# Optimization experiments

Measured on AMD Instinct MI355X. Metric: run time of the kernel, lower is better.

The kernel has to match this reference:

```python
"""One inference step (DEPTH layers) of a hybrid decoder trunk serving a prompt group and a sample group with the same weights.

Trunk: even layers = parallel head groups of a multi-scale causal pooling mixer (A) and a chunked causal spatial-gating MLP (B) behind one combined input projection and one output projection; odd layers = short gated convolution mixer (C). Every mixer branch carries its own SiLU gate path (Mamba-style widening, no separate channel mixer). Every layer then cross-attends (4 heads) into 256 memory tokens. Pre-RMSNorm, plain residual adds, final RMSNorm. No positional encoding (all mixers are position-aware by construction).

Inputs:
  x_prompt    (BATCH, SEQ, D_MODEL)          prompt tokens, positions 0..SEQ-1
  x_sample    (DEC_BATCH, DEC_SEQ, D_MODEL)  new tokens at positions PAST_LEN..PAST_LEN+DEC_SEQ-1
  mem_prompt  (BATCH, N_MEM, D_MODEL)        memory tokens of the prompt group
  state_pool  (N_EVEN, DEC_BATCH, POOL_CTX, W_A)   last 15 pooling-input rows per even layer
  state_conv  (N_ODD, DEC_BATCH, CONV_CTX, W_C)    last 2 convolution-input rows per odd layer
  cache_mem_k (DEPTH, DEC_BATCH, N_MEM, XA_HEADS, XA_HD)  memory keys per layer
  cache_mem_v (DEPTH, DEC_BATCH, N_MEM, XA_HEADS, XA_HD)  memory values per layer
  followed by the weights.
N_EVEN = (DEPTH + 1) // 2, N_ODD = DEPTH // 2.

Output tuple:
  y_prompt          (BATCH, SEQ, D_MODEL)
  y_sample          (DEC_BATCH, DEC_SEQ, D_MODEL)
  new_pool_prompt   (N_EVEN, BATCH, POOL_CTX, W_A)
  new_pool_sample   (N_EVEN, DEC_BATCH, POOL_CTX, W_A)
  new_conv_prompt   (N_ODD, BATCH, CONV_CTX, W_C)
  new_conv_sample   (N_ODD, DEC_BATCH, CONV_CTX, W_C)
  new_sgu_v_sample  (N_EVEN, DEC_BATCH, DEC_SEQ, W_B)   normalised v rows opening the new 128-chunk
  new_mem_k_prompt  (DEPTH, BATCH, N_MEM, XA_HEADS, XA_HD)
  new_mem_v_prompt  (DEPTH, BATCH, N_MEM, XA_HEADS, XA_HD)
"""
import jax, jax.numpy as jnp
from jax import lax

D_MODEL = 1024
BATCH = 8
SEQ = 2048
DEPTH = 4
DEC_BATCH = 128
DEC_SEQ = 1
PAST_LEN = 16384

W_A = D_MODEL
W_B = D_MODEL
W_C = 2 * D_MODEL
POOL_WINDOWS = (2, 4, 8, 16)
POOL_GROUPS = 4
POOL_GW = W_A // POOL_GROUPS
POOL_CTX = 15
SGU_GROUPS = 4
SGU_GW = W_B // SGU_GROUPS
CHUNK = 128
CONV_WIDTH = 3
CONV_CTX = CONV_WIDTH - 1
N_MEM = 256
XA_HEADS = 4
XA_HD = D_MODEL // XA_HEADS
EPS = 1e-6


def rms_norm(x, g):
    xf = x.astype(jnp.float32)
    y = xf * lax.rsqrt(jnp.mean(xf * xf, axis=-1, keepdims=True) + EPS)
    return (y * g.astype(jnp.float32)).astype(x.dtype)


def causal_multi_pool(ext, n_new, pos0):
    """ext: (b, POOL_CTX + n_new, W_A), context rows then new rows.
    Returns trailing-window mean minus the token for the n_new rows, per channel group."""
    n_ctx = ext.shape[1] - n_new
    cs = jnp.cumsum(ext.astype(jnp.float32), axis=1)
    cs = jnp.pad(cs, ((0, 0), (1, 0), (0, 0)))
    pos = pos0 + jnp.arange(n_new)
    outs = []
    for g, w in enumerate(POOL_WINDOWS):
        sl = slice(g * POOL_GW, (g + 1) * POOL_GW)
        hi = cs[:, n_ctx + 1:n_ctx + 1 + n_new, sl]
        lo = cs[:, n_ctx + 1 - w:n_ctx + 1 - w + n_new, sl]
        cnt = jnp.minimum(pos + 1, w).astype(jnp.float32)[None, :, None]
        outs.append((hi - lo) / cnt)
    mean = jnp.concatenate(outs, axis=-1)
    return (mean - ext[:, n_ctx:].astype(jnp.float32)).astype(ext.dtype)


def chunk_spatial_mix(v, w_s, b_s):
    """v: (b, L, W_B); sequence starts on a chunk boundary. Causal per-chunk position mixing per head group."""
    b, L, _ = v.shape
    n_chunks = -(-L // CHUNK)
    lp = n_chunks * CHUNK
    vp = jnp.pad(v, ((0, 0), (0, lp - L), (0, 0))).reshape(b, n_chunks, CHUNK, SGU_GROUPS, SGU_GW)
    mask = jnp.tril(jnp.ones((CHUNK, CHUNK), dtype=bool))
    w = jnp.where(mask[None], w_s, jnp.zeros_like(w_s))
    mixed = jnp.einsum('gts,bnsgc->bntgc', w, vp) + b_s.T[None, None, :, :, None]
    return mixed.reshape(b, lp, W_B)[:, :L]


def pool_sgu_mixer(h, pool_buf, pos0, w_in, pool_maps, pool_scale, sgu_w, sgu_b, sgu_g, w_out):
    """h: (b, L, D). Returns mixer output, new pooling buffer, normalised v rows."""
    b, L, _ = h.shape
    z = h @ w_in
    xa = z[..., :W_A]
    ga = z[..., W_A:2 * W_A]
    u = z[..., 2 * W_A:2 * W_A + W_B]
    v = z[..., 2 * W_A + W_B:2 * W_A + 2 * W_B]
    gb = z[..., 2 * W_A + 2 * W_B:]
    ext = jnp.concatenate([pool_buf, xa], axis=1)
    pooled = causal_multi_pool(ext, L, pos0).reshape(b, L, POOL_GROUPS, POOL_GW)
    ya = jnp.einsum('blgc,gcd->blgd', pooled, pool_maps).reshape(b, L, W_A) * pool_scale
    ya = ya * jax.nn.silu(ga)
    vn = rms_norm(v, sgu_g)
    yb = u * chunk_spatial_mix(vn, sgu_w, sgu_b) * jax.nn.silu(gb)
    out = jnp.concatenate([ya, yb], axis=-1) @ w_out
    return out, ext[:, -POOL_CTX:], vn


def short_conv_mixer(h, conv_buf, w_in, conv_w, w_out):
    """h: (b, L, D). y = W_out(B * conv3(C * x) * silu(g))."""
    L = h.shape[1]
    z = h @ w_in
    bg = z[..., :W_C]
    cg = z[..., W_C:2 * W_C]
    xc = z[..., 2 * W_C:3 * W_C]
    g = z[..., 3 * W_C:]
    ext = jnp.concatenate([conv_buf, cg * xc], axis=1)
    y = conv_w[0] * ext[:, 0:L] + conv_w[1] * ext[:, 1:L + 1] + conv_w[2] * ext[:, 2:L + 2]
    out = (bg * y * jax.nn.silu(g)) @ w_out
    return out, ext[:, -CONV_CTX:]


def memory_kv(mem, g, w_k, w_v):
    b, m, _ = mem.shape
    mn = rms_norm(mem, g)
    k = (mn @ w_k).reshape(b, m, XA_HEADS, XA_HD)
    v = (mn @ w_v).reshape(b, m, XA_HEADS, XA_HD)
    return k, v


def cross_attend(h, k, v, w_q, w_o):
    b, L, _ = h.shape
    q = (h @ w_q).reshape(b, L, XA_HEADS, XA_HD)
    s = jnp.einsum('blhd,bmhd->bhlm', q, k).astype(jnp.float32) * (XA_HD ** -0.5)
    p = jax.nn.softmax(s, axis=-1).astype(v.dtype)
    o = jnp.einsum('bhlm,bmhd->blhd', p, v).reshape(b, L, D_MODEL)
    return o @ w_o


def setup_inputs(seed: int = 0) -> dict:
    key = jax.random.key(seed)
    ks = jax.random.split(key, 26)
    n_even = (DEPTH + 1) // 2
    n_odd = DEPTH // 2

    def nrm(k, shape, scale=1.0):
        return jax.random.normal(k, shape, jnp.float32) * scale

    return {
        "x_prompt": nrm(ks[0], (BATCH, SEQ, D_MODEL)),
        "x_sample": nrm(ks[1], (DEC_BATCH, DEC_SEQ, D_MODEL)),
        "mem_prompt": nrm(ks[2], (BATCH, N_MEM, D_MODEL)),
        "state_pool": nrm(ks[3], (n_even, DEC_BATCH, POOL_CTX, W_A)),
        "state_conv": nrm(ks[4], (n_odd, DEC_BATCH, CONV_CTX, W_C)),
        "cache_mem_k": nrm(ks[5], (DEPTH, DEC_BATCH, N_MEM, XA_HEADS, XA_HD)),
        "cache_mem_v": nrm(ks[6], (DEPTH, DEC_BATCH, N_MEM, XA_HEADS, XA_HD)),
        "norm_mix_g": 1.0 + nrm(ks[7], (DEPTH, D_MODEL), 0.05),
        "norm_xattn_g": 1.0 + nrm(ks[8], (DEPTH, D_MODEL), 0.05),
        "norm_mem_g": 1.0 + nrm(ks[9], (DEPTH, D_MODEL), 0.05),
        "w_in_ab": nrm(ks[10], (n_even, D_MODEL, 2 * W_A + 3 * W_B), D_MODEL ** -0.5),
        "pool_maps": nrm(ks[11], (n_even, POOL_GROUPS, POOL_GW, POOL_GW), POOL_GW ** -0.5),
        "pool_scale": 0.5 + nrm(ks[12], (n_even, W_A), 0.05),
        "sgu_w": nrm(ks[13], (n_even, SGU_GROUPS, CHUNK, CHUNK), CHUNK ** -0.5),
        "sgu_b": 1.0 + nrm(ks[14], (n_even, SGU_GROUPS, CHUNK), 0.1),
        "sgu_g": 1.0 + nrm(ks[15], (n_even, W_B), 0.05),
        "w_out_ab": nrm(ks[16], (n_even, W_A + W_B, D_MODEL), (W_A + W_B) ** -0.5),
        "w_in_c": nrm(ks[17], (n_odd, D_MODEL, 4 * W_C), D_MODEL ** -0.5),
        "conv_w": nrm(ks[18], (n_odd, CONV_WIDTH, W_C), CONV_WIDTH ** -0.5),
        "w_out_c": nrm(ks[19], (n_odd, W_C, D_MODEL), W_C ** -0.5),
        "w_q": nrm(ks[20], (DEPTH, D_MODEL, D_MODEL), D_MODEL ** -0.5),
        "w_k": nrm(ks[21], (DEPTH, D_MODEL, D_MODEL), D_MODEL ** -0.5),
        "w_v": nrm(ks[22], (DEPTH, D_MODEL, D_MODEL), D_MODEL ** -0.5),
        "w_o": nrm(ks[23], (DEPTH, D_MODEL, D_MODEL), D_MODEL ** -0.5),
        "norm_final_g": 1.0 + nrm(ks[24], (D_MODEL,), 0.05),
    }


def reference(x_prompt, x_sample, mem_prompt, state_pool, state_conv, cache_mem_k, cache_mem_v,
              norm_mix_g, norm_xattn_g, norm_mem_g, w_in_ab, pool_maps, pool_scale, sgu_w, sgu_b,
              sgu_g, w_out_ab, w_in_c, conv_w, w_out_c, w_q, w_k, w_v, w_o, norm_final_g):
    bp = x_prompt.shape[0]
    xp, xs = x_prompt, x_sample
    pool_p, pool_s, conv_p, conv_s, vrows_s, mem_k_p, mem_v_p = [], [], [], [], [], [], []
    for i in range(DEPTH):
        j = i // 2
        hp = rms_norm(xp, norm_mix_g[i])
        hs = rms_norm(xs, norm_mix_g[i])
        if i % 2 == 0:
            prm = (w_in_ab[j], pool_maps[j], pool_scale[j], sgu_w[j], sgu_b[j], sgu_g[j], w_out_ab[j])
            zero_buf = jnp.zeros((bp, POOL_CTX, W_A), xp.dtype)
            op, buf_p, _ = pool_sgu_mixer(hp, zero_buf, 0, *prm)
            os_, buf_s, v_s = pool_sgu_mixer(hs, state_pool[j], PAST_LEN, *prm)
            pool_p.append(buf_p)
            pool_s.append(buf_s)
            vrows_s.append(v_s)
        else:
            zero_buf = jnp.zeros((bp, CONV_CTX, W_C), xp.dtype)
            op, buf_p = short_conv_mixer(hp, zero_buf, w_in_c[j], conv_w[j], w_out_c[j])
            os_, buf_s = short_conv_mixer(hs, state_conv[j], w_in_c[j], conv_w[j], w_out_c[j])
            conv_p.append(buf_p)
            conv_s.append(buf_s)
        xp = xp + op
        xs = xs + os_
        kp, vp = memory_kv(mem_prompt, norm_mem_g[i], w_k[i], w_v[i])
        mem_k_p.append(kp)
        mem_v_p.append(vp)
        xp = xp + cross_attend(rms_norm(xp, norm_xattn_g[i]), kp, vp, w_q[i], w_o[i])
        xs = xs + cross_attend(rms_norm(xs, norm_xattn_g[i]), cache_mem_k[i], cache_mem_v[i], w_q[i], w_o[i])
    y_prompt = rms_norm(xp, norm_final_g)
    y_sample = rms_norm(xs, norm_final_g)
    return (y_prompt, y_sample, jnp.stack(pool_p), jnp.stack(pool_s), jnp.stack(conv_p), jnp.stack(conv_s),
            jnp.stack(vrows_s), jnp.stack(mem_k_p), jnp.stack(mem_v_p))
```

## Files before the change

### kernel.hip

```cpp
#include <hip/hip_runtime.h>
#include <cstdio>
#include <cstdint>
#ifndef REP_MASK
#define REP_MASK 0
#endif
namespace pg8 {
#define PG8_LAS __attribute__((address_space(3)))
typedef unsigned short bf16_t;
typedef short bf16x8 __attribute__((ext_vector_type(8)));
typedef float f32x4 __attribute__((ext_vector_type(4)));
typedef unsigned u32x4 __attribute__((ext_vector_type(4)));
constexpr int BM = 256, BK = 64, HALF = 128, HTB = HALF * BK * 2  , STAGE_BYTES = 8 * HTB, NXCD = 8, WGM = 8;

__host__ __device__ __forceinline__ int lds_byte(int r, int c) { const int st = (r >> 4) * 2 + (c >> 5), rr = r & 15, cc = c & 31, ob = rr * 64 + cc * 2; return st * 1024 + (ob ^ (((ob >> 9) & 1) << 5)); }
__host__ __device__ __forceinline__ void stage_rc(int b, int& R, int& C) { const int st = b / 1024, sb = b % 1024, swz = sb ^ (((sb >> 9) & 1) << 5); R = (st >> 1) * 16 + swz / 64; C = (st & 1) * 32 + (swz % 64) / 2; }
__host__ __device__ __forceinline__ int perm32(int rho) { const int n = rho >> 4, i = rho & 15; return 8 * (i >> 2) + 4 * n + (i & 3); }

struct Unit { int pm, pn; };
struct Gemm { const bf16_t* A; const bf16_t* Bt; int M, N, K; };

struct StaticOrder {
    int nM, nN, nwg, G, c;
    __host__ __device__ __forceinline__ void init(int M, int N, int G_, int c_) { nM = M / BM; nN = N / BM; nwg = nM * nN; G = G_; c = c_; }
    __host__ __device__ __forceinline__ bool next(int i, Unit& u) const {
        const long L = (long)i * G + c; if (L >= nwg) return false;
        int wgid = (int)L; { const int q = nwg / NXCD, r = nwg % NXCD, xcd = wgid % NXCD, off = wgid / NXCD; wgid = (xcd < r ? xcd * (q + 1) : r * (q + 1) + (xcd - r) * q) + off; }
        const int nig = WGM * nN, gid = wgid / nig, fm = gid * WGM, gsz = (nM - fm) < WGM ? (nM - fm) : WGM;
        u.pm = fm + ((wgid % nig) % gsz); u.pn = (wgid % nig) / gsz; return true;
    }
    __device__ __forceinline__ void a_ready(const Unit&) const {}
    __device__ __forceinline__ void done(const Unit&) const {}
};

__device__ __forceinline__ unsigned cvt_pk_bf16(float lo, float hi) { unsigned r; asm volatile("v_cvt_pk_bf16_f32 %0, %1, %2" : "=v"(r) : "v"(lo), "v"(hi)); return r; }
template <class Epi, class Sched, bool ALIGN_EPI = false, bool SP2 = false>
__device__ __forceinline__ void gemm_phase(PG8_LAS unsigned char* lds, const Gemm g, const Sched& S, const Epi& E) {
    int tid_ = threadIdx.x; asm volatile("" : "+v"(tid_));
    const int tid = tid_, wid = __builtin_amdgcn_readfirstlane(tid >> 6), lane = tid & 63, wr = wid >> 2, wc = wid & 3, fr = lane & 15, fq = lane >> 4;
    const int K = g.K, nt = K / BK;
    unsigned voffA[2], voffB[2];
#pragma unroll
    for (int i = 0; i < 2; ++i) { int R, C; stage_rc(tid * 16 + i * 8192, R, C); const int Rb = Epi::PERM ? ((R & ~31) + perm32(R & 31)) : R;
        voffA[i] = (unsigned)(R * K + C) * 2u; voffB[i] = (unsigned)(Rb * K + C) * 2u; }
    const size_t kstep = (size_t)(BK * 2);
    const size_t hstep = (size_t)HALF * K * 2;
    const size_t tstep = 2 * hstep;
    const unsigned ldsw = (unsigned)wid * 1024u;
    const int aoff = lds_byte(wr * 64 + fr, fq * 8), boff = lds_byte(wc * 32 + fr, fq * 8);
#define PG8_SA(b, h) (((b) * 2 + (h)) * HTB)
#define PG8_SB(b, h) ((4 + (b) * 2 + (h)) * HTB)
#define PG8_STAGE(bufoff, gbase, voff) do { _Pragma("unroll") for (int _i = 0; _i < 2; ++_i) \
        __builtin_amdgcn_global_load_lds((const unsigned*)((const char*)(gbase) + (voff)[_i]), (PG8_LAS unsigned*)(lds + (bufoff) + ldsw + _i * 8192), 16, 0, 0); } while (0)
#define PG8_LDA(dst, b, h) do { _Pragma("unroll") for (int m = 0; m < 4; ++m) _Pragma("unroll") for (int k = 0; k < 2; ++k) dst[m][k] = *(const PG8_LAS bf16x8*)(lds + PG8_SA(b, h) + aoff + m * 2048 + k * 1024); } while (0)
#define PG8_LDB(dst, b, h) do { _Pragma("unroll") for (int n = 0; n < 2; ++n) _Pragma("unroll") for (int k = 0; k < 2; ++k) dst[n][k] = *(const PG8_LAS bf16x8*)(lds + PG8_SB(b, h) + boff + n * 2048 + k * 1024); } while (0)
#define PG8_MMA(ai, bj, At, Bt) do { __builtin_amdgcn_s_setprio(1); _Pragma("unroll") for (int m = 0; m < 4; ++m) _Pragma("unroll") for (int n = 0; n < 2; ++n) _Pragma("unroll") for (int k = 0; k < 2; ++k) \
        acc[ai][bj][m][n] = __builtin_amdgcn_mfma_f32_16x16x32_bf16(Bt[n][k], At[m][k], acc[ai][bj][m][n], 0, 0, 0); __builtin_amdgcn_s_setprio(0); } while (0)
#define PG8_WAIT_V(n) asm volatile("s_waitcnt vmcnt(" #n ")" ::: "memory")
#define PG8_WAIT_L(n) asm volatile("s_waitcnt lgkmcnt(" #n ")" ::: "memory")
#define PG8_BAR __builtin_amdgcn_s_barrier()
#define PG8_SCHED __builtin_amdgcn_sched_barrier(0)
    Unit cur, nxt; int ui = 0;
    if (!S.next(0, cur)) return;
    f32x4 acc[2][2][4][2];
#pragma unroll
    for (int a = 0; a < 2; ++a)
#pragma unroll
        for (int b = 0; b < 2; ++b)
#pragma unroll
            for (int m = 0; m < 4; ++m)
#pragma unroll
                for (int n = 0; n < 2; ++n) acc[a][b][m][n] = (f32x4){0.f, 0.f, 0.f, 0.f};
    bf16x8 At[4][2], B0[2][2], B1[2][2];
    const char* cA = (const char*)g.A + (size_t)cur.pm * tstep; const char* cB = (const char*)g.Bt + (size_t)cur.pn * tstep;
    S.a_ready(cur);
    if constexpr (SP2) {
        PG8_STAGE(PG8_SB(0, 0), cB, voffB); PG8_STAGE(PG8_SB(0, 1), cB + hstep, voffB); PG8_STAGE(PG8_SA(0, 0), cA, voffA); PG8_STAGE(PG8_SA(0, 1), cA + hstep, voffA);
        if (wr == 1) PG8_BAR;
        PG8_WAIT_V(2); PG8_BAR;
        PG8_STAGE(PG8_SB(1, 0), cB + kstep, voffB); PG8_STAGE(PG8_SA(1, 0), cA + kstep, voffA); PG8_STAGE(PG8_SB(1, 1), cB + hstep + kstep, voffB);
        PG8_WAIT_V(6); PG8_BAR;
    } else {
        PG8_STAGE(PG8_SB(0, 0), cB, voffB); PG8_STAGE(PG8_SA(0, 0), cA, voffA); PG8_STAGE(PG8_SB(0, 1), cB + hstep, voffB); PG8_STAGE(PG8_SA(0, 1), cA + hstep, voffA);
        if (wr == 1) PG8_BAR;
        PG8_WAIT_V(4); PG8_BAR;
        PG8_STAGE(PG8_SB(1, 0), cB + kstep, voffB); PG8_STAGE(PG8_SA(1, 0), cA + kstep, voffA); PG8_STAGE(PG8_SB(1, 1), cB + hstep + kstep, voffB);
        PG8_WAIT_V(6); PG8_BAR;
    }
    for (;;) {
        const bool has_next = S.next(ui + 1, nxt);
        const char* nA = has_next ? (const char*)g.A + (size_t)nxt.pm * tstep : cA; const char* nB = has_next ? (const char*)g.Bt + (size_t)nxt.pn * tstep : cB;
        for (int t = 0; t < nt; t += 2) {
            const bool last = (t == nt - 2);
            const char* a1 = cA + (size_t)(t + 1) * kstep;
            const char* a2 = last ? nA : cA + (size_t)(t + 2) * kstep; const char* b2 = last ? nB : cB + (size_t)(t + 2) * kstep;
            const char* a3 = a2 + kstep; const char* b3 = b2 + kstep;
            if (last && has_next) S.a_ready(nxt);
            if constexpr (SP2) {
            PG8_LDB(B0, 0, 0); PG8_LDB(B1, 0, 1); PG8_SCHED; PG8_LDA(At, 0, 0); PG8_STAGE(PG8_SA(1, 1), a1 + hstep, voffA);
            PG8_WAIT_V(8); PG8_WAIT_L(0); PG8_BAR; PG8_MMA(0, 0, At, B0); PG8_MMA(0, 1, At, B1); PG8_BAR; PG8_SCHED;
            PG8_LDA(At, 0, 1); PG8_STAGE(PG8_SB(0, 0), b2, voffB); PG8_STAGE(PG8_SB(0, 1), b2 + hstep, voffB); PG8_STAGE(PG8_SA(0, 0), a2, voffA);
            PG8_WAIT_V(8); PG8_WAIT_L(0); PG8_BAR; PG8_MMA(1, 0, At, B0); PG8_MMA(1, 1, At, B1); PG8_BAR; PG8_SCHED;
            PG8_LDB(B0, 1, 0); PG8_LDB(B1, 1, 1); PG8_SCHED; PG8_LDA(At, 1, 0); PG8_STAGE(PG8_SA(0, 1), a2 + hstep, voffA);
            PG8_WAIT_V(8); PG8_WAIT_L(0); PG8_BAR; PG8_MMA(0, 0, At, B0); PG8_MMA(0, 1, At, B1); PG8_BAR; PG8_SCHED;
            PG8_LDA(At, 1, 1); PG8_STAGE(PG8_SB(1, 0), b3, voffB); PG8_STAGE(PG8_SB(1, 1), b3 + hstep, voffB); PG8_STAGE(PG8_SA(1, 0), a3, voffA);
            PG8_WAIT_V(8); PG8_WAIT_L(0); PG8_BAR; PG8_MMA(1, 0, At, B0); PG8_MMA(1, 1, At, B1); PG8_BAR; PG8_SCHED;
            } else {
            PG8_LDB(B0, 0, 0); PG8_SCHED; PG8_LDA(At, 0, 0); PG8_STAGE(PG8_SA(1, 1), a1 + hstep, voffA);
            PG8_WAIT_L(8); PG8_BAR; PG8_WAIT_L(0); PG8_MMA(0, 0, At, B0); PG8_BAR; PG8_SCHED;
            PG8_LDB(B1, 0, 1); PG8_STAGE(PG8_SB(0, 0), b2, voffB);
            PG8_BAR; PG8_WAIT_L(0); PG8_MMA(0, 1, At, B1); PG8_BAR;
            PG8_LDA(At, 0, 1); PG8_STAGE(PG8_SA(0, 0), a2, voffA);
            PG8_BAR; PG8_WAIT_L(0); PG8_MMA(1, 0, At, B0); PG8_BAR; PG8_SCHED;
            PG8_STAGE(PG8_SB(0, 1), b2 + hstep, voffB);
            PG8_WAIT_V(6); PG8_BAR; PG8_MMA(1, 1, At, B1); PG8_BAR;
            PG8_LDB(B0, 1, 0); PG8_SCHED; PG8_LDA(At, 1, 0); PG8_STAGE(PG8_SA(0, 1), a2 + hstep, voffA);
            PG8_WAIT_L(8); PG8_BAR; PG8_WAIT_L(0); PG8_MMA(0, 0, At, B0); PG8_BAR; PG8_SCHED;
            PG8_LDB(B1, 1, 1); PG8_STAGE(PG8_SB(1, 0), b3, voffB);
            PG8_BAR; PG8_WAIT_L(0); PG8_MMA(0, 1, At, B1); PG8_BAR;
            PG8_LDA(At, 1, 1); PG8_STAGE(PG8_SA(1, 0), a3, voffA);
            PG8_BAR; PG8_WAIT_L(0); PG8_MMA(1, 0, At, B0); PG8_BAR; PG8_SCHED;
            PG8_STAGE(PG8_SB(1, 1), b3 + hstep, voffB);
            PG8_WAIT_V(6); PG8_BAR; PG8_MMA(1, 1, At, B1); PG8_BAR;
            }
        }
        if constexpr (ALIGN_EPI) { if (wr == 0) PG8_BAR; }
        if constexpr (!Epi::AFTER_DRAIN) { for (int rep_ = 0; rep_ < 1 + (Epi::REP_EPI ? 1 : 0); ++rep_) E(acc, cur, wr, wc, fr, fq); S.done(cur); }
        if (!has_next) break;
#pragma unroll
        for (int a = 0; a < 2; ++a)
#pragma unroll
            for (int b = 0; b < 2; ++b)
#pragma unroll
                for (int m = 0; m < 4; ++m)
#pragma unroll
                    for (int n = 0; n < 2; ++n) acc[a][b][m][n] = (f32x4){0.f, 0.f, 0.f, 0.f};
        cur = nxt; cA = nA; cB = nB; ++ui;
        if constexpr (ALIGN_EPI) { if (wr == 1) PG8_BAR; }
    }
    PG8_WAIT_V(0);
    if constexpr (!ALIGN_EPI) { if (wr == 0) PG8_BAR; }
    PG8_BAR;
    if constexpr (Epi::AFTER_DRAIN) { E.fused(acc, cur, wr, wc, fr, fq, lds, wid, lane); S.done(cur); }
#undef PG8_SA
#undef PG8_SB
#undef PG8_STAGE
#undef PG8_LDA
#undef PG8_LDB
#undef PG8_MMA
#undef PG8_WAIT_V
#undef PG8_WAIT_L
#undef PG8_BAR
#undef PG8_SCHED
}
}

using pg8::bf16_t; using pg8::bf16x8; using pg8::f32x4; using pg8::u32x4; using pg8::Unit; using pg8::cvt_pk_bf16;
#define GAS __attribute__((address_space(1)))
#define LAS __attribute__((address_space(3)))
typedef unsigned u32x2 __attribute__((ext_vector_type(2)));
typedef short s16x4 __attribute__((ext_vector_type(4)));
typedef GAS unsigned gu32;
#define RLX_AGENT __ATOMIC_RELAXED, __HIP_MEMORY_SCOPE_AGENT

constexpr int NWAVES = 8;
constexpr int D = 1024, MP = 16384, MS = 128, SEQ = 2048, NBATCH = 8, NMEM = 256, MMEM = 2048, DEPTH = 4;
constexpr int NAB = 5120, NC = 8192;
constexpr float EPS = 1e-6f;
constexpr float QSCALE = 0.0625f * 1.4426950408889634f;

constexpr size_t O_Y = 0, O_YS = O_Y + (size_t)MP * D, O_POOLP = O_YS + (size_t)MS * D, O_POOLS = O_POOLP + 2 * 8 * 15 * 1024,
                 O_CONVP = O_POOLS + (size_t)2 * 128 * 15 * 1024, O_CONVS = O_CONVP + 2 * 8 * 2 * 2048, O_SGUV = O_CONVS + (size_t)2 * 128 * 2 * 2048,
                 O_MEMK = O_SGUV + 2 * 128 * 1024, O_MEMV = O_MEMK + (size_t)4 * MMEM * D, O_END = O_MEMV + (size_t)4 * MMEM * D;
static_assert(O_END == 39239680, "output size");

constexpr size_t MiB = 1u << 20;
constexpr size_t WS_CTL = 0, CTL_ZERO_BYTES = 1 * MiB;
constexpr size_t WS_AB1 = 2 * MiB, WS_C1 = 22 * MiB, WS_AB2 = 54 * MiB, WS_C2 = 62 * MiB, WS_WQ = 70 * MiB, WS_WKV = 78 * MiB, WS_WO = 94 * MiB, WS_PMT = 102 * MiB;
constexpr size_t WS_XB = 104 * MiB;
constexpr size_t WS_RSQ = 137 * MiB, WS_VSQ = 138 * MiB;
constexpr size_t WS_SMALL = 139 * MiB;
constexpr size_t WS_Z = 140 * MiB;
constexpr size_t WS_A2 = 268 * MiB;
constexpr size_t WS_Q = 332 * MiB, WS_O = 364 * MiB;
constexpr size_t WS_MEMB = 396 * MiB, WS_KB = 400 * MiB, WS_VB = 416 * MiB;
constexpr size_t WS_XS = 432 * MiB, WS_SZ = 433 * MiB, WS_SA2 = 437 * MiB, WS_SQ = 438 * MiB, WS_SO = 439 * MiB, WS_SIDE = 440 * MiB  , WS_END = 444 * MiB;
constexpr int CW_BAR = 4096;

constexpr int RING_BYTES = 131072, LDSCTL_OFF = RING_BYTES, MISC_OFF = LDSCTL_OFF + 320, HALO_OFF = RING_BYTES + 1024  , LDS_BYTES = 147456;

#define LDS_WAIT() asm volatile("s_waitcnt lgkmcnt(0)" ::: "memory")

#define XB_TMO      128
#define XB_XCNT(j)  (256  + 64 * (j))
#define XB_XSUB(j)  (1280 + 64 * (j))
#define XB_XGEN(j)  (2304 + 64 * (j))
#define XB_TOP      3328
#define XB_TOPGEN   3392
#define XCD_BAR_WORDS 3456
#define XB_SPIN_CAP (1u << 18)

__device__ __forceinline__ unsigned xb_ld(unsigned* p)              { return __hip_atomic_load(p, __ATOMIC_RELAXED, __HIP_MEMORY_SCOPE_AGENT); }
__device__ __forceinline__ unsigned xb_add(unsigned* p, unsigned v) { return __hip_atomic_fetch_add(p, v, __ATOMIC_RELAXED, __HIP_MEMORY_SCOPE_AGENT); }
__device__ __forceinline__ unsigned xb_xcc_id() { return (unsigned)__builtin_amdgcn_s_getreg((3 << 11) | 20) & 0xFu; }
#define XB_SPIN(cond, bar) do { unsigned _sp = 0; while (cond) { __builtin_amdgcn_s_sleep(1); \
    if ((++_sp & 255u) == 0u) { if (xb_ld(&(bar)[XB_TMO])) break; if (_sp > XB_SPIN_CAP) { atomicAdd(&(bar)[XB_TMO], 1u); break; } } } } while (0)

struct XcdBarrier {
    unsigned* bar; unsigned x;
    volatile LAS unsigned* st;
};

__device__ __forceinline__ XcdBarrier xcd_barrier_post(unsigned* bar, volatile LAS unsigned* st) {
    XcdBarrier b; b.bar = bar; b.x = xb_xcc_id(); b.st = st;
    if (threadIdx.x == 0) (void)xb_add(&bar[XB_XCNT(b.x)], 1u);
    return b;
}
__device__ __forceinline__ void xcd_barrier_complete(unsigned* bar, unsigned x, unsigned& nloc, unsigned& nx) {
    const unsigned G = gridDim.x * gridDim.y * gridDim.z;
    unsigned sum, cnt, mine, sp = 0u;
    for (;;) {
        sum = 0u; cnt = 0u; mine = 0u;
#pragma unroll
        for (unsigned j = 0; j < 16; ++j) { const unsigned c = xb_ld(&bar[XB_XCNT(j)]); sum += c; cnt += (c > 0u) ? 1u : 0u; mine = (j == x) ? c : mine; }
        if (sum == G) break;
        __builtin_amdgcn_s_sleep(1);
        if ((++sp & 255u) == 0u) { if (xb_ld(&bar[XB_TMO])) break; if (sp > XB_SPIN_CAP) { atomicAdd(&bar[XB_TMO], 1u); break; } }
    }
    nloc = mine > 0u ? mine : 1u; nx = cnt > 0u ? cnt : 1u;
}

__device__ __forceinline__ void xcd_barrier(const XcdBarrier& b) {
    asm volatile("s_waitcnt vmcnt(0)" ::: "memory");
    __syncthreads();
    if (threadIdx.x == 0) {
        unsigned* bar = b.bar;
        __builtin_amdgcn_s_waitcnt(0);
        unsigned nloc = b.st[0], nx = b.st[1];
        if (nloc == 0u) { xcd_barrier_complete(bar, b.x, nloc, nx); b.st[0] = nloc; b.st[1] = nx; }
        const unsigned old = xb_add(&bar[XB_XSUB(b.x)], 1u);
        const unsigned gen = old / nloc;
        if (old + 1u == (gen + 1u) * nloc) {
            __builtin_amdgcn_fence(__ATOMIC_RELEASE, "agent");
            asm volatile("s_waitcnt vmcnt(0)" ::: "memory");
            const unsigned og = xb_add(&bar[XB_TOP], 1u);
            const unsigned tg = og / nx;
            if (og + 1u == (tg + 1u) * nx) xb_add(&bar[XB_TOPGEN], 1u);
            else XB_SPIN(xb_ld(&bar[XB_TOPGEN]) == tg, bar);
            __builtin_amdgcn_fence(__ATOMIC_ACQUIRE, "agent");
            xb_add(&bar[XB_XGEN(b.x)], 1u);
            asm volatile("s_waitcnt vmcnt(0)" ::: "memory");
        } else {
            XB_SPIN(xb_ld(&bar[XB_XGEN(b.x)]) == gen, bar);
            __builtin_amdgcn_fence(__ATOMIC_ACQUIRE, "agent");
            asm volatile("s_waitcnt vmcnt(0)" ::: "memory");
        }
    }
    __syncthreads();
}

typedef const float* fptr_t;
typedef __attribute__((address_space(4))) const fptr_t* in_tab_t;
struct Frame {
    LAS unsigned char* lds;
    int tid, lane, wave, G, bx;
    in_tab_t in;
    float* out;
    unsigned char* ws;
};
__device__ __forceinline__ unsigned long long uni64(unsigned long long v) { const unsigned lo = __builtin_amdgcn_readfirstlane((unsigned)v), hi = __builtin_amdgcn_readfirstlane((unsigned)(v >> 32)); return ((unsigned long long)hi << 32) | lo; }
__device__ __forceinline__ Frame launder(const Frame& F0) {
    Frame F = F0;
    int g_ = __builtin_amdgcn_readfirstlane(F0.G), b_ = __builtin_amdgcn_readfirstlane(F0.bx);
    unsigned long long w_ = uni64((unsigned long long)F0.ws), o_ = uni64((unsigned long long)F0.out), i_ = uni64((unsigned long long)F0.in);
    asm volatile("" : "+v"(F.tid), "+s"(g_), "+s"(b_), "+s"(w_), "+s"(o_), "+s"(i_));
    F.G = g_; F.bx = b_; F.ws = (unsigned char*)(GAS unsigned char*)w_; F.out = (float*)(GAS float*)o_; F.in = (in_tab_t)i_;
    F.lane = F.tid & 63; F.wave = __builtin_amdgcn_readfirstlane(F.tid >> 6);
    return F;
}
#define FIN(k) ((const float*)(const GAS float*)(F.in[k]))


__device__ __forceinline__ float wave_sum(float v) {
#pragma unroll
    for (int o = 1; o < 64; o <<= 1) v += __shfl_xor(v, o);
    return v;
}
__device__ __forceinline__ float silu_f(float x) { return x * __builtin_amdgcn_rcpf(1.f + __builtin_amdgcn_exp2f(-1.4426950408889634f * x)); }
__device__ __forceinline__ f32x4 silu4(f32x4 v) { return (f32x4){silu_f(v[0]), silu_f(v[1]), silu_f(v[2]), silu_f(v[3])}; }
__device__ __forceinline__ float dot4(f32x4 a, f32x4 b) { return (a[0] * b[0] + a[1] * b[1]) + (a[2] * b[2] + a[3] * b[3]); }
__device__ __forceinline__ u32x4 pack8(f32x4 a, f32x4 b) { u32x4 w; w.x = cvt_pk_bf16(a[0], a[1]); w.y = cvt_pk_bf16(a[2], a[3]); w.z = cvt_pk_bf16(b[0], b[1]); w.w = cvt_pk_bf16(b[2], b[3]); return w; }
__device__ __forceinline__ u32x2 pack4(f32x4 a) { u32x2 w; w.x = cvt_pk_bf16(a[0], a[1]); w.y = cvt_pk_bf16(a[2], a[3]); return w; }
__device__ __forceinline__ float bflo(unsigned w) { return __uint_as_float(w << 16); }
__device__ __forceinline__ float bfhi(unsigned w) { return __uint_as_float(w & 0xffff0000u); }
__device__ __forceinline__ void unpack8(u32x4 w, f32x4& a, f32x4& b) { a = (f32x4){bflo(w.x), bfhi(w.x), bflo(w.y), bfhi(w.y)}; b = (f32x4){bflo(w.z), bfhi(w.z), bflo(w.w), bfhi(w.w)}; }
__device__ __forceinline__ f32x4 unpack4(u32x2 w) { return (f32x4){bflo(w.x), bfhi(w.x), bflo(w.y), bfhi(w.y)}; }
__device__ __forceinline__ float rstd16(const float* p) {
    const f32x4 a = ((const f32x4*)p)[0], b = ((const f32x4*)p)[1], c = ((const f32x4*)p)[2], d = ((const f32x4*)p)[3];
    const f32x4 s = (a + b) + (c + d);
    return rsqrtf(((s[0] + s[1]) + (s[2] + s[3])) * (1.0f / D) + EPS);
}
__device__ __forceinline__ float rstd32(const float* p) {
    f32x4 s = ((const f32x4*)p)[0];
#pragma unroll
    for (int i = 1; i < 8; ++i) s += ((const f32x4*)p)[i];
    return rsqrtf(((s[0] + s[1]) + (s[2] + s[3])) * (1.0f / D) + EPS);
}
__host__ __device__ __forceinline__ int src_even(int n) {
    const int tile = n >> 8, o = n & 255;
    if (tile < 8) return n;
    if (tile < 12) return 3072 + (n - 2048);
    const int cb = tile - 12;
    return o < 128 ? 2048 + 128 * cb + o : 4096 + 128 * cb + (o - 128);
}
__host__ __device__ __forceinline__ int src_odd(int n) {
    const int pn = n >> 8, p = n & 255, q = ((p >> 7) << 1) | ((p >> 2) & 1), ch = 64 * pn + 16 * ((p >> 5) & 3) + 4 * ((p >> 3) & 3) + (p & 3);
    const int base = q == 0 ? 2048 : (q == 1 ? 4096 : (q == 2 ? 0 : 6144));
    return base + ch;
}

struct EpiG1Even {
    static constexpr bool PERM = true, AFTER_DRAIN = false, REP_EPI = (REP_MASK >> 12) & 1;
    const float* rsq; bf16_t* Z; float* vsq; float* pool_out;
    __device__ __forceinline__ void operator()(const f32x4 (&acc)[2][2][4][2], const Unit& u, int wr, int wc, int fr_, int fq_) const {
        int fr = fr_, fq = fq_; asm volatile("" : "+v"(fr), "+v"(fq));
        const int tile = u.pn, cw = wc * 32 + 8 * fq;
#pragma unroll
        for (int ai = 0; ai < 2; ++ai)
#pragma unroll
            for (int m = 0; m < 4; ++m) {
                const int row = u.pm * 256 + ai * 128 + wr * 64 + m * 16 + fr;
                const float rs = rstd16(rsq + (size_t)row * 16);
                if (tile < 12) {
                    const int kind = tile >> 2;
                    bf16_t* dst = Z + (size_t)kind * MP * D + (size_t)row * D + (tile & 3) * 256 + cw;
                    float ss = 0.f;
#pragma unroll
                    for (int bj = 0; bj < 2; ++bj) {
                        f32x4 v0 = acc[ai][bj][m][0] * rs, v1 = acc[ai][bj][m][1] * rs;
                        if (kind == 1) { v0 = silu4(v0); v1 = silu4(v1); }
                        if (kind == 2) ss += dot4(v0, v0) + dot4(v1, v1);
                        *(u32x4*)(dst + bj * 128) = pack8(v0, v1);
                        if (kind == 0 && (row & 2047) >= 2033) {
                            float* po = pool_out + ((size_t)(row >> 11) * 15 + ((row & 2047) - 2033)) * 1024 + (tile & 3) * 256 + bj * 128 + cw;
                            *(f32x4*)po = v0; *(f32x4*)(po + 4) = v1;
                        }
                    }
                    if (kind == 2) { ss += __shfl_xor(ss, 16); ss += __shfl_xor(ss, 32); if (fq == 0) vsq[(size_t)row * 16 + (tile - 8) * 4 + wc] = ss; }
                } else {
                    const int cb = tile - 12;
                    bf16_t* dst = Z + (size_t)3 * MP * D + (size_t)row * D + cb * 128 + cw;
                    const f32x4 u0 = acc[ai][0][m][0] * rs, u1 = acc[ai][0][m][1] * rs, g0 = acc[ai][1][m][0] * rs, g1 = acc[ai][1][m][1] * rs;
                    *(u32x4*)dst = pack8(u0 * silu4(g0), u1 * silu4(g1));
                }
            }
    }
};
__device__ __forceinline__ float dpp_shr1(float old, float v) { return __builtin_bit_cast(float, __builtin_amdgcn_update_dpp(__builtin_bit_cast(int, old), __builtin_bit_cast(int, v), 0x111, 0xf, 0xf, false)); }
__device__ __forceinline__ float dpp_shr2(float old, float v) { return __builtin_bit_cast(float, __builtin_amdgcn_update_dpp(__builtin_bit_cast(int, old), __builtin_bit_cast(int, v), 0x112, 0xf, 0xf, false)); }
struct EpiG1Odd {
    static constexpr bool PERM = true, AFTER_DRAIN = false, REP_EPI = false;
    const float* rsq; bf16_t* A2; const float* cw; float* conv_out; float* side; LAS float* halo;
    __device__ __forceinline__ void operator()(const f32x4 (&acc)[2][2][4][2], const Unit& u, int wr, int wc, int fr_, int fq_) const {
        int fr = fr_, fq = fq_; asm volatile("" : "+v"(fr), "+v"(fq));
        const int chl = wc * 16 + 4 * fq, ch = u.pn * 64 + chl;
        const f32x4 w0 = *(const f32x4*)(cw + ch), w1 = *(const f32x4*)(cw + 2048 + ch), w2 = *(const f32x4*)(cw + 4096 + ch);
        f32x4 e[2][4]; float rsv[2][4];
#pragma unroll
        for (int ai = 0; ai < 2; ++ai)
#pragma unroll
            for (int m = 0; m < 4; ++m) {
                const int rb = 8 * ai + 4 * wr + m, row = u.pm * 256 + 16 * rb + fr;
                const float rs = rstd16(rsq + (size_t)row * 16); rsv[ai][m] = rs;
                e[ai][m] = (acc[ai][0][m][0] * rs) * (acc[ai][0][m][1] * rs);
                if (fr >= 14) *(LAS f32x4*)(halo + (rb * 2 + (fr - 14)) * 64 + chl) = e[ai][m];
                if (m & 1) asm volatile("" ::: "memory");
            }
        asm volatile("s_waitcnt lgkmcnt(0)" ::: "memory"); __builtin_amdgcn_s_barrier(); asm volatile("" ::: "memory");
        float* sd = side + (size_t)u.pm * 6 * 2048 + ch;
#pragma unroll
        for (int ai = 0; ai < 2; ++ai)
#pragma unroll
            for (int m = 0; m < 4; ++m) {
                const int rb = 8 * ai + 4 * wr + m, row = u.pm * 256 + 16 * rb + fr;
                const float rs = rsv[ai][m];
                const f32x4 sg = (acc[ai][1][m][0] * rs) * silu4(acc[ai][1][m][1] * rs);
                f32x4 h0 = (f32x4){0.f, 0.f, 0.f, 0.f}, h1 = h0;
                if (rb > 0) { h0 = *(const LAS f32x4*)(halo + ((rb - 1) * 2 + 0) * 64 + chl); h1 = *(const LAS f32x4*)(halo + ((rb - 1) * 2 + 1) * 64 + chl); }
                const f32x4 hx = fr == 0 ? h0 : h1, ev = e[ai][m];
                f32x4 e1, e2;
#pragma unroll
                for (int k = 0; k < 4; ++k) { e1[k] = dpp_shr1(h1[k], ev[k]); e2[k] = dpp_shr2(hx[k], ev[k]); }
                const f32x4 a = sg * (w0 * e2 + w1 * e1 + w2 * ev);
                const bool top = (rb == 0 && fr < 2);
                if (!(top && (u.pm & 7) != 0)) *(u32x2*)(A2 + (size_t)row * 2048 + ch) = pack4(a);
                if (top) { *(f32x4*)(sd + fr * 2048) = ev; *(f32x4*)(sd + (4 + fr) * 2048) = sg; }
                if (rb == 15 && fr >= 14) {
                    *(f32x4*)(sd + (2 + fr - 14) * 2048) = ev;
                    if ((u.pm & 7) == 7) *(f32x4*)(conv_out + ((size_t)(u.pm >> 3) * 2 + (fr - 14)) * 2048 + ch) = ev;
                }
            }
    }
};
__device__ __forceinline__ void conv_fixup(const float* side, const float* cw, bf16_t* A2, int pm, int tid) {
    if ((pm & 7) == 0) return;
    const int ch = 4 * tid;
    const float* sp = side + (size_t)(pm - 1) * 6 * 2048 + ch; const float* sc = side + (size_t)pm * 6 * 2048 + ch;
    const f32x4 em2 = *(const f32x4*)(sp + 2 * 2048), em1 = *(const f32x4*)(sp + 3 * 2048), e0 = *(const f32x4*)sc, e1 = *(const f32x4*)(sc + 2048), s0 = *(const f32x4*)(sc + 4 * 2048), s1 = *(const f32x4*)(sc + 5 * 2048);
    const f32x4 w0 = *(const f32x4*)(cw + ch), w1 = *(const f32x4*)(cw + 2048 + ch), w2 = *(const f32x4*)(cw + 4096 + ch);
    *(u32x2*)(A2 + (size_t)(pm * 256) * 2048 + ch) = pack4(s0 * (w0 * em2 + w1 * em1 + w2 * e0));
    *(u32x2*)(A2 + (size_t)(pm * 256 + 1) * 2048 + ch) = pack4(s1 * (w0 * em1 + w1 * e0 + w2 * e1));
}
struct EpiRes {
    static constexpr bool PERM = true, AFTER_DRAIN = false, REP_EPI = false;
    bf16_t* xb; float* rsq;
    __device__ __forceinline__ void operator()(const f32x4 (&acc)[2][2][4][2], const Unit& u, int wr, int wc, int fr_, int fq_) const {
        int fr = fr_, fq = fq_; asm volatile("" : "+v"(fr), "+v"(fq));
        const int cw = wc * 32 + 8 * fq;
#pragma unroll
        for (int ai = 0; ai < 2; ++ai)
#pragma unroll
            for (int m = 0; m < 4; ++m) {
                const int row = u.pm * 256 + ai * 128 + wr * 64 + m * 16 + fr;
                float ss = 0.f;
#pragma unroll
                for (int bj = 0; bj < 2; ++bj) {
                    bf16_t* p = xb + (size_t)row * D + u.pn * 256 + bj * 128 + cw;
                    f32x4 b0, b1; unpack8(*(const u32x4*)p, b0, b1);
                    const u32x4 wv = pack8(b0 + acc[ai][bj][m][0], b1 + acc[ai][bj][m][1]);
                    *(u32x4*)p = wv;
                    f32x4 r0, r1; unpack8(wv, r0, r1);
                    ss += dot4(r0, r0) + dot4(r1, r1);
                }
                ss += __shfl_xor(ss, 16); ss += __shfl_xor(ss, 32);
                if (fq == 0) rsq[(size_t)row * 16 + u.pn * 4 + wc] = ss;
            }
    }
};
struct EpiQ {
    static constexpr bool PERM = true, AFTER_DRAIN = false, REP_EPI = false;
    const float* rsq; bf16_t* Q;
    __device__ __forceinline__ void operator()(const f32x4 (&acc)[2][2][4][2], const Unit& u, int wr, int wc, int fr_, int fq_) const {
        int fr = fr_, fq = fq_; asm volatile("" : "+v"(fr), "+v"(fq));
        const int cw = wc * 32 + 8 * fq;
#pragma unroll
        for (int ai = 0; ai < 2; ++ai)
#pragma unroll
            for (int m = 0; m < 4; ++m) {
                const int row = u.pm * 256 + ai * 128 + wr * 64 + m * 16 + fr;
                const float rs = rstd16(rsq + (size_t)row * 16);
#pragma unroll
                for (int bj = 0; bj < 2; ++bj) *(u32x4*)(Q + (size_t)row * D + u.pn * 256 + bj * 128 + cw) = pack8(acc[ai][bj][m][0] * rs, acc[ai][bj][m][1] * rs);
            }
    }
};
struct EpiMemKV {
    static constexpr bool PERM = true, AFTER_DRAIN = false, REP_EPI = false;
    const float* rstdm; float* outk; float* outv; bf16_t* kb; bf16_t* vb;
    __device__ __forceinline__ void operator()(const f32x4 (&acc)[2][2][4][2], const Unit& u, int wr, int wc, int fr_, int fq_) const {
        int fr = fr_, fq = fq_; asm volatile("" : "+v"(fr), "+v"(fq));
        const int layer = u.pn >> 3, isv = (u.pn >> 2) & 1, cw = (u.pn & 3) * 256 + wc * 32 + 8 * fq;
        float* of = (isv ? outv : outk) + (size_t)layer * MMEM * D; bf16_t* ob = (isv ? vb : kb) + (size_t)layer * MMEM * D;
#pragma unroll
        for (int ai = 0; ai < 2; ++ai)
#pragma unroll
            for (int m = 0; m < 4; ++m) {
                const int row = u.pm * 256 + ai * 128 + wr * 64 + m * 16 + fr;
                const float rs = rstdm[row];
#pragma unroll
                for (int bj = 0; bj < 2; ++bj) {
                    const size_t off = (size_t)row * D + bj * 128 + cw;
                    const f32x4 v0 = acc[ai][bj][m][0] * rs, v1 = acc[ai][bj][m][1] * rs;
                    *(f32x4*)(of + off) = v0; *(f32x4*)(of + off + 4) = v1;
                    *(u32x4*)(ob + off) = pack8(v0, v1);
                }
            }
    }
};

__device__ __forceinline__ void p0_tr_item(const float* W, int ldw, int k0, int srccol, const float* gk, float sc, bf16_t* WT, int K, int dstn0, LAS float* scr, int lane) {
    float v[32];
    const float* wp = W + (size_t)(k0 + (lane >> 5)) * ldw + srccol;
#pragma unroll
    for (int i = 0; i < 32; ++i) v[i] = wp[(size_t)(2 * i) * ldw];
#pragma unroll
    for (int i = 0; i < 32; ++i) scr[(2 * i + (lane >> 5)) * 33 + (lane & 31)] = v[i];
    LDS_WAIT(); asm volatile("" ::: "memory");
    const int c = lane & 7;
    f32x4 g0 = (f32x4){sc, sc, sc, sc}, g1 = g0;
    if (gk) { g0 = *(const f32x4*)(gk + k0 + 8 * c) * sc; g1 = *(const f32x4*)(gk + k0 + 8 * c + 4) * sc; }
#pragma unroll
    for (int jj = 0; jj < 4; ++jj) {
        const int n = (lane >> 3) + 8 * jj; const LAS float* s = scr + (8 * c) * 33 + n;
        u32x4 o; o.x = cvt_pk_bf16(s[0 * 33] * g0[0], s[1 * 33] * g0[1]); o.y = cvt_pk_bf16(s[2 * 33] * g0[2], s[3 * 33] * g0[3]); o.z = cvt_pk_bf16(s[4 * 33] * g1[0], s[5 * 33] * g1[1]); o.w = cvt_pk_bf16(s[6 * 33] * g1[2], s[7 * 33] * g1[3]);
        *(u32x4*)(WT + (size_t)(dstn0 + n) * K + k0 + 8 * c) = o;
    }
    LDS_WAIT(); asm volatile("" ::: "memory");
}
__device__ __forceinline__ void p0_tr_matrix(const float* W, int ldw, int K, int Nd, const float* gk, float sc, bf16_t* WT, int perm, int r, LAS float* scr, int lane) {
    const int nblk = Nd / 32, kb = r / nblk, nb = r % nblk, dstn0 = 32 * nb, dn = dstn0 + (lane & 31);
    const int srccol = perm == 0 ? dn : (perm == 1 ? src_even(dn) : src_odd(dn));
    p0_tr_item(W, ldw, 64 * kb, srccol, gk, sc, WT, K, dstn0, scr, lane);
}
__device__ __forceinline__ float p0_row(const float* src, bf16_t* dst, float* copy, int lane) {
    const f32x4* xr = (const f32x4*)src + lane;
    f32x4 v[4]; float s = 0.f;
#pragma unroll
    for (int jj = 0; jj < 4; ++jj) { v[jj] = xr[64 * jj]; s += dot4(v[jj], v[jj]); }
    s = wave_sum(s);
    u32x2* o8 = (u32x2*)dst + lane;
#pragma unroll
    for (int jj = 0; jj < 4; ++jj) o8[64 * jj] = pack4(v[jj]);
    if (copy) {
#pragma unroll
        for (int jj = 0; jj < 4; ++jj) ((f32x4*)copy + lane)[64 * jj] = v[jj];
    }
    return s;
}
__device__ __forceinline__ void p0_prologue(Frame& F0) {
    Frame F = launder(F0);
    LAS float* scr = (LAS float*)(F.lds + F.wave * 16384);
    const int gw = F.bx * NWAVES + F.wave, NGW = F.G * NWAVES, lane = F.lane;
    constexpr int I_AB1 = 16 * (NAB / 32), I_C1 = 16 * (NC / 32), I_2 = 32 * 32, I_SQ = 16 * 32, I_PM = 4 * 8;
    constexpr int NITEMS = 2 * I_AB1 + 2 * I_C1 + 4 * I_2 + 16 * I_SQ + 8 * I_PM;
    for (int it = gw; it < NITEMS; it += NGW) {
        int r = it;
        if (r < 2 * I_AB1) { const int jj = r / I_AB1; p0_tr_matrix(FIN(10) + (size_t)jj * D * NAB, NAB, D, NAB, FIN(7) + 2 * jj * D, 1.f, ((bf16_t*)(F.ws + WS_AB1)) + (size_t)jj * NAB * D, 1, r % I_AB1, scr, lane); continue; } r -= 2 * I_AB1;
        if (r < 2 * I_C1) { const int jj = r / I_C1; p0_tr_matrix(FIN(17) + (size_t)jj * D * NC, NC, D, NC, FIN(7) + (2 * jj + 1) * D, 1.f, ((bf16_t*)(F.ws + WS_C1)) + (size_t)jj * NC * D, 2, r % I_C1, scr, lane); continue; } r -= 2 * I_C1;
        if (r < 2 * I_2) { const int jj = r / I_2; p0_tr_matrix(FIN(16) + (size_t)jj * 2048 * D, D, 2048, D, nullptr, 1.f, ((bf16_t*)(F.ws + WS_AB2)) + (size_t)jj * D * 2048, 0, r % I_2, scr, lane); continue; } r -= 2 * I_2;
        if (r < 2 * I_2) { const int jj = r / I_2; p0_tr_matrix(FIN(19) + (size_t)jj * 2048 * D, D, 2048, D, nullptr, 1.f, ((bf16_t*)(F.ws + WS_C2)) + (size_t)jj * D * 2048, 0, r % I_2, scr, lane); continue; } r -= 2 * I_2;
        if (r < 4 * I_SQ) { const int l = r / I_SQ; p0_tr_matrix(FIN(20) + (size_t)l * D * D, D, D, D, FIN(8) + l * D, QSCALE, ((bf16_t*)(F.ws + WS_WQ)) + (size_t)l * D * D, 0, r % I_SQ, scr, lane); continue; } r -= 4 * I_SQ;
        if (r < 4 * I_SQ) { const int l = r / I_SQ; p0_tr_matrix(FIN(21) + (size_t)l * D * D, D, D, D, FIN(9) + l * D, 1.f, ((bf16_t*)(F.ws + WS_WKV)) + (size_t)(2 * l) * D * D, 0, r % I_SQ, scr, lane); continue; } r -= 4 * I_SQ;
        if (r < 4 * I_SQ) { const int l = r / I_SQ; p0_tr_matrix(FIN(22) + (size_t)l * D * D, D, D, D, FIN(9) + l * D, 1.f, ((bf16_t*)(F.ws + WS_WKV)) + (size_t)(2 * l + 1) * D * D, 0, r % I_SQ, scr, lane); continue; } r -= 4 * I_SQ;
        if (r < 4 * I_SQ) { const int l = r / I_SQ; p0_tr_matrix(FIN(23) + (size_t)l * D * D, D, D, D, nullptr, 1.f, ((bf16_t*)(F.ws + WS_WO)) + (size_t)l * D * D, 0, r % I_SQ, scr, lane); continue; } r -= 4 * I_SQ;
        { const int jg = r / I_PM; p0_tr_matrix(FIN(11) + (size_t)jg * 65536, 256, 256, 256, nullptr, 1.f, ((bf16_t*)(F.ws + WS_PMT)) + (size_t)jg * 65536, 0, r % I_PM, scr, lane); }
    }
    for (int m = gw; m < MP + MS + MMEM; m += NGW) {
        if (m < MP) {
            const float s = p0_row(FIN(0) + (size_t)m * D, ((bf16_t*)(F.ws + WS_XB)) + (size_t)m * D, nullptr, lane);
            if (lane < 16) ((float*)(F.ws + WS_RSQ))[(size_t)m * 16 + lane] = lane == 0 ? s : 0.f;
        } else if (m < MP + MS) {
            const int b = m - MP;
            const float s = p0_row(FIN(1) + (size_t)b * D, ((bf16_t*)(F.ws + WS_XB)) + (size_t)m * D, ((float*)(F.ws + WS_XS)) + (size_t)b * D, lane);
            if (lane < 32) ((float*)(F.ws + WS_SMALL))[b * 32 + lane] = lane == 0 ? s : 0.f;
        } else {
            const int t = m - MP - MS;
            const float s = p0_row(FIN(2) + (size_t)t * D, ((bf16_t*)(F.ws + WS_MEMB)) + (size_t)t * D, nullptr, lane);
            if (lane == 0) ((float*)(F.ws + WS_SMALL + 65536))[t] = rsqrtf(s * (1.0f / D) + EPS);
        }
    }
}

__device__ __forceinline__ bf16x8 tr_frag(LAS unsigned char* p0, LAS unsigned char* p1) {
    const s16x4 lo = __builtin_amdgcn_ds_read_tr16_b64_v4i16((LAS s16x4*)p0);
    const s16x4 hi = __builtin_amdgcn_ds_read_tr16_b64_v4i16((LAS s16x4*)p1);
    return (bf16x8){lo[0], lo[1], lo[2], lo[3], hi[0], hi[1], hi[2], hi[3]};
}
#define MFMA16(a, b, c) __builtin_amdgcn_mfma_f32_16x16x32_bf16((a), (b), (c), 0, 0, 0)

constexpr int SGU_AS = 0, SGU_VS = 34816, SGU_RV = 34816 + 67584;
__device__ __forceinline__ void sgu_unit(Frame& F0, int j, int n, int g) {
    Frame F = launder(F0);
    LAS unsigned char* lds = F.lds;
    const int tid = F.tid, lane = F.lane, w = F.wave, fr = lane & 15, fq = lane >> 4, row0 = n * 128;
    LAS float* rvs = (LAS float*)(lds + SGU_RV);
    if (tid < 128) rvs[tid] = rstd16(((float*)(F.ws + WS_VSQ)) + (size_t)(row0 + tid) * 16);
    const bf16_t* ZV = ((bf16_t*)(F.ws + WS_Z)) + (size_t)2 * MP * D;
#pragma unroll
    for (int i = 0; i < 8; ++i) {
        const int idx = tid + 512 * i, s = idx >> 5, c8 = idx & 31;
        *(LAS u32x4*)(lds + SGU_VS + s * 528 + c8 * 16) = *(const u32x4*)(ZV + (size_t)(row0 + s) * D + g * 256 + c8 * 8);
    }
    __syncthreads();
    const float* wg = FIN(13) + (size_t)(j * 4 + g) * 16384;
#pragma unroll
    for (int i = 0; i < 4; ++i) {
        const int idx = tid + 512 * i, t = idx >> 4, s0 = (idx & 15) * 8;
        const f32x4 a = *(const f32x4*)(wg + t * 128 + s0), b = *(const f32x4*)(wg + t * 128 + s0 + 4);
        float v[8];
#pragma unroll
        for (int e = 0; e < 4; ++e) { v[e] = (s0 + e <= t) ? a[e] * rvs[s0 + e] : 0.f; v[4 + e] = (s0 + 4 + e <= t) ? b[e] * rvs[s0 + 4 + e] : 0.f; }
        u32x4 o; o.x = cvt_pk_bf16(v[0], v[1]); o.y = cvt_pk_bf16(v[2], v[3]); o.z = cvt_pk_bf16(v[4], v[5]); o.w = cvt_pk_bf16(v[6], v[7]);
        *(LAS u32x4*)(lds + SGU_AS + t * 272 + s0 * 2) = o;
    }
    __syncthreads();
    f32x4 acc[8][2];
#pragma unroll
    for (int mt = 0; mt < 8; ++mt) { acc[mt][0] = (f32x4){0.f, 0.f, 0.f, 0.f}; acc[mt][1] = (f32x4){0.f, 0.f, 0.f, 0.f}; }
#pragma unroll
    for (int ks = 0; ks < 4; ++ks) {
        bf16x8 Bf[2];
#pragma unroll
        for (int nt = 0; nt < 2; ++nt) {
            LAS unsigned char* p = lds + SGU_VS + (32 * ks + 8 * fq + (fr >> 2)) * 528 + (32 * w + 16 * nt + 4 * (fr & 3)) * 2;
            Bf[nt] = tr_frag(p, p + 4 * 528);
        }
#pragma unroll
        for (int mt = 0; mt < 8; ++mt) {
            if (32 * ks <= 16 * mt + 15) {
                const bf16x8 Af = *(LAS bf16x8*)(lds + SGU_AS + (16 * mt + fr) * 272 + (32 * ks + 8 * fq) * 2);
                acc[mt][0] = MFMA16(Bf[0], Af, acc[mt][0]); acc[mt][1] = MFMA16(Bf[1], Af, acc[mt][1]);
            }
        }
    }
    const bf16_t* ZUG = ((bf16_t*)(F.ws + WS_Z)) + (size_t)3 * MP * D;
#pragma unroll
    for (int nt = 0; nt < 2; ++nt) {
        const int c = g * 256 + 32 * w + 16 * nt + 4 * fq;
        const f32x4 gg = *(const f32x4*)(FIN(15) + j * 1024 + c);
#pragma unroll
        for (int mt = 0; mt < 8; ++mt) {
            const int t = 16 * mt + fr;
            const float bb = FIN(14)[(j * 4 + g) * 128 + t];
            const f32x4 ug = unpack4(*(const u32x2*)(ZUG + (size_t)(row0 + t) * D + c));
            *(u32x2*)(((bf16_t*)(F.ws + WS_A2)) + (size_t)(row0 + t) * 2048 + 1024 + c) = pack4(ug * (acc[mt][nt] * gg + bb));
        }
    }
    __syncthreads();
}
__device__ __forceinline__ void pool_unit(Frame& F0, int j, int n, int g) {
    Frame F = launder(F0);
    LAS unsigned char* lds = F.lds;
    const int tid = F.tid, lane = F.lane, w = F.wave, fr = lane & 15, fq = lane >> 4, row0 = n * 128;
    {
        const int cb = tid & 31, t0 = (tid >> 5) * 8, win = 2 << g, pos0 = (row0 & 2047) + t0;
        const bf16_t* xa = ((bf16_t*)(F.ws + WS_Z)) + (size_t)(row0 + t0) * D + g * 256 + cb * 8;
        f32x4 S0 = (f32x4){0.f, 0.f, 0.f, 0.f}, S1 = S0;
        for (int i = 1; i < win; ++i) if (pos0 - i >= 0) { f32x4 a, b; unpack8(*(const u32x4*)(xa - (size_t)i * D), a, b); S0 += a; S1 += b; }
#pragma unroll
        for (int r = 0; r < 8; ++r) {
            f32x4 a, b; unpack8(*(const u32x4*)(xa + (size_t)r * D), a, b); S0 += a; S1 += b;
            const int cnt = (pos0 + r + 1) < win ? (pos0 + r + 1) : win; const float ic = 1.0f / (float)cnt;
            *(LAS u32x4*)(lds + (t0 + r) * 528 + cb * 16) = pack8(S0 * ic - a, S1 * ic - b);
            if (pos0 + r - (win - 1) >= 0) { f32x4 c, d; unpack8(*(const u32x4*)(xa + ((ptrdiff_t)r - (win - 1)) * D), c, d); S0 -= c; S1 -= d; }
        }
    }
    __syncthreads();
    f32x4 acc[8][2];
#pragma unroll
    for (int mt = 0; mt < 8; ++mt) { acc[mt][0] = (f32x4){0.f, 0.f, 0.f, 0.f}; acc[mt][1] = (f32x4){0.f, 0.f, 0.f, 0.f}; }
    const bf16_t* pm = ((bf16_t*)(F.ws + WS_PMT)) + (size_t)(j * 4 + g) * 65536 + (size_t)(32 * w + fr) * 256 + 8 * fq;
#pragma unroll
    for (int ks = 0; ks < 8; ++ks) {
        const bf16x8 B0 = *(const bf16x8*)(pm + 32 * ks), B1 = *(const bf16x8*)(pm + 16 * 256 + 32 * ks);
#pragma unroll
        for (int mt = 0; mt < 8; ++mt) {
            const bf16x8 Af = *(LAS bf16x8*)(lds + (16 * mt + fr) * 528 + (32 * ks + 8 * fq) * 2);
            acc[mt][0] = MFMA16(B0, Af, acc[mt][0]); acc[mt][1] = MFMA16(B1, Af, acc[mt][1]);
        }
    }
    const bf16_t* ZSGA = ((bf16_t*)(F.ws + WS_Z)) + (size_t)1 * MP * D;
#pragma unroll
    for (int nt = 0; nt < 2; ++nt) {
        const int c = g * 256 + 32 * w + 16 * nt + 4 * fq;
        const f32x4 ps = *(const f32x4*)(FIN(12) + j * 1024 + c);
#pragma unroll
        for (int mt = 0; mt < 8; ++mt) {
            const int t = 16 * mt + fr;
            const f32x4 sg = unpack4(*(const u32x2*)(ZSGA + (size_t)(row0 + t) * D + c));
            *(u32x2*)(((bf16_t*)(F.ws + WS_A2)) + (size_t)(row0 + t) * 2048 + c) = pack4(acc[mt][nt] * ps * sg);
        }
    }
    __syncthreads();
}
constexpr int ATT_SLOT = 64 * 528;
__device__ __forceinline__ void attn_prompt(Frame& F0, int layer) {
    Frame F = launder(F0);
    LAS unsigned char* lds = F.lds;
    const int tid = F.tid, lane = F.lane, w = F.wave, fr = lane & 15, fq = lane >> 4;
    const bf16_t* Kl = ((bf16_t*)(F.ws + WS_KB)) + (size_t)layer * MMEM * D; const bf16_t* Vl = ((bf16_t*)(F.ws + WS_VB)) + (size_t)layer * MMEM * D;
    for (int unit = F.bx; unit < 512; unit += F.G) {
        const int bh = unit >> 4, b = bh >> 2, h = bh & 3, qb = unit & 15;
        const size_t rowq = (size_t)b * SEQ + qb * 128 + 16 * w + fr;
        bf16x8 Qf[8];
#pragma unroll
        for (int ks = 0; ks < 8; ++ks) Qf[ks] = *(const bf16x8*)(((bf16_t*)(F.ws + WS_Q)) + rowq * D + h * 256 + 32 * ks + 8 * fq);
        const bf16_t* kbase = Kl + (size_t)(b * 256) * D + h * 256; const bf16_t* vbase = Vl + (size_t)(b * 256) * D + h * 256;
        u32x4 st[4];
#define ATT_GLOAD(c) do { const bf16_t* src_ = ((c) < 4 ? kbase : vbase) + (size_t)(64 * ((c) & 3)) * D; _Pragma("unroll") for (int i_ = 0; i_ < 4; ++i_) { const int idx_ = tid + 512 * i_; st[i_] = *(const u32x4*)(src_ + (size_t)(idx_ >> 5) * D + (idx_ & 31) * 8); } } while (0)
#define ATT_LSTORE(slot) do { _Pragma("unroll") for (int i_ = 0; i_ < 4; ++i_) { const int idx_ = tid + 512 * i_; *(LAS u32x4*)(lds + (slot) * ATT_SLOT + (idx_ >> 5) * 528 + (idx_ & 31) * 16) = st[i_]; } } while (0)
        f32x4 S[16], Oa[16]; bf16x8 Pf[8]; float inv = 0.f;
#pragma unroll
        for (int i = 0; i < 16; ++i) { S[i] = (f32x4){0.f, 0.f, 0.f, 0.f}; Oa[i] = (f32x4){0.f, 0.f, 0.f, 0.f}; }
        ATT_GLOAD(0); ATT_LSTORE(0); __syncthreads();
#pragma unroll
        for (int c = 0; c < 8; ++c) {
            if (c < 7) ATT_GLOAD(c + 1);
            LAS unsigned char* slot = lds + (c & 1) * ATT_SLOT;
            if (c < 4) {
#pragma unroll
                for (int ml = 0; ml < 4; ++ml)
#pragma unroll
                    for (int ks = 0; ks < 8; ++ks) {
                        const bf16x8 Kf = *(LAS bf16x8*)(slot + (16 * ml + fr) * 528 + (32 * ks + 8 * fq) * 2);
                        S[4 * c + ml] = MFMA16(Kf, Qf[ks], S[4 * c + ml]);
                    }
                if (c == 3) {
                    float mx = S[0][0];
#pragma unroll
                    for (int i = 0; i < 16; ++i) { mx = fmaxf(mx, fmaxf(fmaxf(S[i][0], S[i][1]), fmaxf(S[i][2], S[i][3]))); }
                    mx = fmaxf(mx, __shfl_xor(mx, 16)); mx = fmaxf(mx, __shfl_xor(mx, 32));
                    float sum = 0.f;
#pragma unroll
                    for (int i = 0; i < 16; ++i) {
#pragma unroll
                        for (int e = 0; e < 4; ++e) { S[i][e] = __builtin_amdgcn_exp2f(S[i][e] - mx); sum += S[i][e]; }
                    }
                    sum += __shfl_xor(sum, 16); sum += __shfl_xor(sum, 32);
                    inv = 1.0f / sum;
#pragma unroll
                    for (int a = 0; a < 8; ++a) {
                        u32x4 pw; pw.x = cvt_pk_bf16(S[2 * a][0], S[2 * a][1]); pw.y = cvt_pk_bf16(S[2 * a][2], S[2 * a][3]); pw.z = cvt_pk_bf16(S[2 * a + 1][0], S[2 * a + 1][1]); pw.w = cvt_pk_bf16(S[2 * a + 1][2], S[2 * a + 1][3]);
                        Pf[a] = __builtin_bit_cast(bf16x8, pw);
                    }
                }
            } else {
#pragma unroll
                for (int al = 0; al < 2; ++al)
#pragma unroll
                    for (int dt = 0; dt < 16; ++dt) {
                        LAS unsigned char* p = slot + (32 * al + 4 * fq + (fr >> 2)) * 528 + (16 * dt + 4 * (fr & 3)) * 2;
                        const bf16x8 Vf = tr_frag(p, p + 16 * 528);
                        Oa[dt] = MFMA16(Vf, Pf[2 * (c - 4) + al], Oa[dt]);
                    }
            }
            if (c < 7) ATT_LSTORE((c + 1) & 1);
            __syncthreads();
        }
#pragma unroll
        for (int dt = 0; dt < 16; ++dt) *(u32x2*)(((bf16_t*)(F.ws + WS_O)) + rowq * D + h * 256 + 16 * dt + 4 * fq) = pack4(Oa[dt] * inv);
#undef ATT_GLOAD
#undef ATT_LSTORE
    }
}

template <class Epi>
__device__ __forceinline__ void skinny_gemm(Frame& F0, const bf16_t* A, const bf16_t* Bt, int N, int K, const Epi& E) {
    Frame F = launder(F0);
    LAS unsigned char* lds = F.lds;
    const int tid = F.tid, lane = F.lane, w = F.wave, fr = lane & 15, fq = lane >> 4;
    const int nstrips = N / 32, kslice = K / 8, nks = kslice / 32;
    for (int strip = F.bx; strip < nstrips; strip += F.G) {
        f32x4 acc[8][2];
#pragma unroll
        for (int mt = 0; mt < 8; ++mt) { acc[mt][0] = (f32x4){0.f, 0.f, 0.f, 0.f}; acc[mt][1] = (f32x4){0.f, 0.f, 0.f, 0.f}; }
        const bf16_t* ap = A + (size_t)fr * K + w * kslice + 8 * fq; const bf16_t* bp = Bt + (size_t)(strip * 32 + fr) * K + w * kslice + 8 * fq;
#pragma unroll 2
        for (int ks = 0; ks < nks; ++ks) {
            const bf16x8 B0 = *(const bf16x8*)(bp + 32 * ks), B1 = *(const bf16x8*)(bp + (size_t)16 * K + 32 * ks);
#pragma unroll
            for (int mt = 0; mt < 8; ++mt) {
                const bf16x8 Af = *(const bf16x8*)(ap + (size_t)(16 * mt) * K + 32 * ks);
                acc[mt][0] = MFMA16(B0, Af, acc[mt][0]); acc[mt][1] = MFMA16(B1, Af, acc[mt][1]);
            }
        }
#pragma unroll
        for (int mt = 0; mt < 8; ++mt)
#pragma unroll
            for (int nt = 0; nt < 2; ++nt) *(LAS f32x4*)(lds + ((size_t)((w * 128 + 16 * mt + fr) * 32 + 16 * nt + 4 * fq)) * 4) = acc[mt][nt];
        __syncthreads();
        const int row = tid >> 2, cq = tid & 3;
        f32x4 s0 = (f32x4){0.f, 0.f, 0.f, 0.f}, s1 = s0;
#pragma unroll
        for (int ww = 0; ww < 8; ++ww) { const LAS f32x4* p = (const LAS f32x4*)(lds + ((size_t)((ww * 128 + row) * 32 + 8 * cq)) * 4); s0 += p[0]; s1 += p[1]; }
        E(row, strip, strip * 32 + 8 * cq, s0, s1);
        __syncthreads();
    }
}
struct SEpiZ {
    const float* rsqs; float* SZ; int ldz, mode;
    __device__ __forceinline__ void operator()(int row, int strip, int col, f32x4 s0, f32x4 s1) const {
        const float rs = rstd32(rsqs + row * 32); const int oc0 = mode == 0 ? src_even(col) : src_odd(col), oc1 = mode == 0 ? src_even(col + 4) : src_odd(col + 4);
        float* p = SZ + (size_t)row * ldz; *(f32x4*)(p + oc0) = s0 * rs; *(f32x4*)(p + oc1) = s1 * rs;
    }
};
struct SEpiRes {
    float* xs; bf16_t* xb; float* rsqs;
    __device__ __forceinline__ void operator()(int row, int strip, int col, f32x4 s0, f32x4 s1) const {
        float* p = xs + (size_t)row * D + col; const f32x4 o0 = *(const f32x4*)p + s0, o1 = *(const f32x4*)(p + 4) + s1;
        *(f32x4*)p = o0; *(f32x4*)(p + 4) = o1; *(u32x4*)(xb + (size_t)row * D + col) = pack8(o0, o1);
        float ss = dot4(o0, o0) + dot4(o1, o1); ss += __shfl_xor(ss, 1); ss += __shfl_xor(ss, 2);
        if ((col & 31) == 0) rsqs[row * 32 + strip] = ss;
    }
};
struct SEpiQ {
    const float* rsqs; float* SQ;
    __device__ __forceinline__ void operator()(int row, int strip, int col, f32x4 s0, f32x4 s1) const {
        const float rs = rstd32(rsqs + row * 32); float* p = SQ + (size_t)row * D + col; *(f32x4*)p = s0 * rs; *(f32x4*)(p + 4) = s1 * rs;
    }
};
__device__ __forceinline__ void sample_mix_even(Frame& F0, int j, int b) {
    Frame F = launder(F0);
    LAS float* pl = (LAS float*)F.lds; LAS float* red = pl + 1024;
    const int tid = F.tid, lane = F.lane, w = F.wave;
    const float* z = ((float*)(F.ws + WS_SZ)) + (size_t)b * 8192;
    float vv[2], ss = 0.f;
#pragma unroll
    for (int k = 0; k < 2; ++k) { vv[k] = z[3072 + tid + 512 * k]; ss += vv[k] * vv[k]; }
    ss = wave_sum(ss); if (lane == 0) red[w] = ss;
#pragma unroll
    for (int k = 0; k < 2; ++k) {
        const int c = tid + 512 * k, g = c >> 8, win = 2 << g; const float xa = z[c];
        const float* st = FIN(3) + ((size_t)(j * 128 + b) * 15) * 1024 + c;
        float s = xa; for (int r = 16 - win; r < 15; ++r) s += st[(size_t)r * 1024];
        pl[c] = s / (float)win - xa;
        float* po = F.out + O_POOLS + ((size_t)(j * 128 + b) * 15) * 1024 + c;
        for (int r = 0; r < 14; ++r) po[(size_t)r * 1024] = st[(size_t)(r + 1) * 1024];
        po[(size_t)14 * 1024] = xa;
    }
    __syncthreads();
    float tot = 0.f;
#pragma unroll
    for (int i = 0; i < 8; ++i) tot += red[i];
    const float rv = rsqrtf(tot * (1.0f / D) + EPS);
#pragma unroll
    for (int k = 0; k < 2; ++k) {
        const int d = tid + 512 * k, g = d >> 8, dd = d & 255;
        const float* pm = FIN(11) + (size_t)(j * 4 + g) * 65536 + dd; const LAS float* pg = pl + g * 256;
        float a = 0.f;
#pragma unroll 8
        for (int c = 0; c < 256; ++c) a += pg[c] * pm[(size_t)c * 256];
        const float ya = a * FIN(12)[j * 1024 + d] * silu_f(z[1024 + d]);
        const float vn = vv[k] * rv * FIN(15)[j * 1024 + d];
        F.out[O_SGUV + (size_t)(j * 128 + b) * 1024 + d] = vn;
        const float mixed = FIN(13)[(size_t)(j * 4 + g) * 16384] * vn + FIN(14)[(j * 4 + g) * 128];
        const float yb = z[2048 + d] * mixed * silu_f(z[4096 + d]);
        ((bf16_t*)(F.ws + WS_SA2))[(size_t)b * 2048 + d] = (bf16_t)(cvt_pk_bf16(ya, 0.f) & 0xffffu); ((bf16_t*)(F.ws + WS_SA2))[(size_t)b * 2048 + 1024 + d] = (bf16_t)(cvt_pk_bf16(yb, 0.f) & 0xffffu);
    }
    __syncthreads();
}
__device__ __forceinline__ void sample_conv_odd(Frame& F0, int j, int b) {
    Frame F = launder(F0);
    const int tid = F.tid;
    const float* z = ((float*)(F.ws + WS_SZ)) + (size_t)b * 8192;
    const float* cw = FIN(18) + (size_t)j * 3 * 2048;
#pragma unroll
    for (int k = 0; k < 4; ++k) {
        const int c = tid + 512 * k;
        const float e = z[2048 + c] * z[4096 + c];
        const float s0 = FIN(4)[((size_t)(j * 128 + b) * 2 + 0) * 2048 + c], s1 = FIN(4)[((size_t)(j * 128 + b) * 2 + 1) * 2048 + c];
        const float y = cw[c] * s0 + cw[2048 + c] * s1 + cw[4096 + c] * e;
        ((bf16_t*)(F.ws + WS_SA2))[(size_t)b * 2048 + c] = (bf16_t)(cvt_pk_bf16(z[c] * y * silu_f(z[6144 + c]), 0.f) & 0xffffu);
        float* po = F.out + O_CONVS + ((size_t)(j * 128 + b) * 2) * 2048 + c; po[0] = s1; po[2048] = e;
    }
}
__device__ __forceinline__ void attn_sample(Frame& F0, int layer) {
    Frame F = launder(F0);
    LAS float* sc = (LAS float*)F.lds;
    LAS float* red = sc + 512;
    const int tid = F.tid, lane = F.lane, w = F.wave;
    for (int item = F.bx; item < 256; item += F.G) {
        const int b = item >> 1, hp = item & 1;
        const float* qp = ((float*)(F.ws + WS_SQ)) + (size_t)b * D + hp * 512;
        const f32x4 q0 = *(const f32x4*)(qp + 4 * lane), q1 = *(const f32x4*)(qp + 256 + 4 * lane);
        const float* kp = FIN(5) + ((size_t)(layer * 128 + b) * 256) * 1024 + hp * 512 + 4 * lane;
        const float* vp = FIN(6) + ((size_t)(layer * 128 + b) * 256) * 1024 + hp * 512 + 4 * lane;
#pragma unroll 8
        for (int mi = 0; mi < 32; ++mi) {
            const int m = 32 * w + mi;
            const f32x4 k0 = __builtin_nontemporal_load((const f32x4*)(kp + (size_t)m * 1024)), k1 = __builtin_nontemporal_load((const f32x4*)(kp + (size_t)m * 1024 + 256));
            const float d0 = wave_sum(dot4(k0, q0)), d1 = wave_sum(dot4(k1, q1));
            if (lane == 0) { sc[m] = d0; sc[256 + m] = d1; }
        }
        __syncthreads();
        float p0[4], p1[4], mx0 = -INFINITY, mx1 = -INFINITY;
#pragma unroll
        for (int i = 0; i < 4; ++i) { p0[i] = sc[lane + 64 * i]; p1[i] = sc[256 + lane + 64 * i]; mx0 = fmaxf(mx0, p0[i]); mx1 = fmaxf(mx1, p1[i]); }
#pragma unroll
        for (int o = 1; o < 64; o <<= 1) { mx0 = fmaxf(mx0, __shfl_xor(mx0, o)); mx1 = fmaxf(mx1, __shfl_xor(mx1, o)); }
        float sm0 = 0.f, sm1 = 0.f;
#pragma unroll
        for (int i = 0; i < 4; ++i) { p0[i] = __builtin_amdgcn_exp2f(p0[i] - mx0); p1[i] = __builtin_amdgcn_exp2f(p1[i] - mx1); sm0 += p0[i]; sm1 += p1[i]; }
        sm0 = wave_sum(sm0); sm1 = wave_sum(sm1);
        const float i0 = 1.0f / sm0, i1 = 1.0f / sm1;
        __syncthreads();
        if (w == 0) {
#pragma unroll
            for (int i = 0; i < 4; ++i) { sc[lane + 64 * i] = p0[i] * i0; sc[256 + lane + 64 * i] = p1[i] * i1; }
        }
        __syncthreads();
        f32x4 a0 = (f32x4){0.f, 0.f, 0.f, 0.f}, a1 = a0;
#pragma unroll 8
        for (int mi = 0; mi < 32; ++mi) {
            const int m = 32 * w + mi;
            const f32x4 v0 = __builtin_nontemporal_load((const f32x4*)(vp + (size_t)m * 1024)), v1 = __builtin_nontemporal_load((const f32x4*)(vp + (size_t)m * 1024 + 256));
            a0 += v0 * sc[m]; a1 += v1 * sc[256 + m];
        }
        *(LAS f32x4*)(red + w * 512 + 4 * lane) = a0; *(LAS f32x4*)(red + w * 512 + 256 + 4 * lane) = a1;
        __syncthreads();
        {
            float o = 0.f;
#pragma unroll
            for (int ww = 0; ww < 8; ++ww) o += red[ww * 512 + tid];
            ((bf16_t*)(F.ws + WS_SO))[(size_t)b * D + hp * 512 + tid] = (bf16_t)(cvt_pk_bf16(o, 0.f) & 0xffffu);
        }
        __syncthreads();
    }
}
#define dpp_mov(v, ctrl, row_mask) __builtin_bit_cast(float, __builtin_amdgcn_update_dpp(0, __builtin_bit_cast(int, (float)(v)), (ctrl), (row_mask), 0xf, false))
__device__ __forceinline__ float wave_sum_dpp(float x) {
    x += dpp_mov(x, 0xB1, 0xf);
    x += dpp_mov(x, 0x4E, 0xf);
    x += dpp_mov(x, 0x141, 0xf);
    x += dpp_mov(x, 0x140, 0xf);
    x += dpp_mov(x, 0x142, 0xa);
    x += dpp_mov(x, 0x143, 0xc);
    return x;
}
constexpr int FA_SC = 69632, FA_RED = 71680;
__device__ __forceinline__ void attn_fused(Frame& F0, int layer) {
    Frame F = launder(F0);
    LAS unsigned char* lds = F.lds;
    const int tid = F.tid, lane = F.lane, w = F.wave, fr = lane & 15, fq = lane >> 4;
    const bf16_t* Kl = ((bf16_t*)(F.ws + WS_KB)) + (size_t)layer * MMEM * D; const bf16_t* Vl = ((bf16_t*)(F.ws + WS_VB)) + (size_t)layer * MMEM * D;
    LAS float* sc = (LAS float*)(lds + FA_SC); LAS float* red = (LAS float*)(lds + FA_RED);
    const int sb = F.bx >> 1, hp = F.bx & 1;
    const float* qp = ((float*)(F.ws + WS_SQ)) + (size_t)sb * D + hp * 512;
    const f32x4 q0 = *(const f32x4*)(qp + 4 * lane), q1 = *(const f32x4*)(qp + 256 + 4 * lane);
    const float* kp = FIN(5) + ((size_t)(layer * 128 + sb) * 256 + 4 * w) * 1024 + hp * 512;
    const float* vp = FIN(6) + ((size_t)(layer * 128 + sb) * 256 + 4 * w) * 1024 + hp * 512;
    const unsigned lo16 = (unsigned)lane * 16u;
    f32x4 sv[8]; f32x4 a0 = (f32x4){0.f, 0.f, 0.f, 0.f}, a1 = a0; float mx0 = 0.f, mx1 = 0.f, iv0 = 0.f, iv1 = 0.f;
#define FA_SLOAD(base, slice) do { unsigned long long pu_ = uni64((unsigned long long)((base) + (size_t)(32 * (slice)) * 1024)); asm volatile("" : "+s"(pu_)); const char* pc_ = (const char*)(const GAS char*)pu_; \
        _Pragma("unroll") for (int r_ = 0; r_ < 4; ++r_) { sv[2 * r_] = __builtin_nontemporal_load((const f32x4*)(pc_ + r_ * 4096 + lo16)); sv[2 * r_ + 1] = __builtin_nontemporal_load((const f32x4*)(pc_ + r_ * 4096 + 1024 + lo16)); } } while (0)
    FA_SLOAD(kp, 0);
#pragma unroll 1
    for (int ui = 0; ui < 2; ++ui) {
        const int unit = F.bx + 256 * ui;
        const int bh = unit >> 4, b = bh >> 2, h = bh & 3, qb = unit & 15;
        const size_t rowq = (size_t)b * SEQ + qb * 128 + 16 * w + fr;
        bf16x8 Qf[8];
#pragma unroll
        for (int ks = 0; ks < 8; ++ks) Qf[ks] = *(const bf16x8*)(((bf16_t*)(F.ws + WS_Q)) + rowq * D + h * 256 + 32 * ks + 8 * fq);
        const bf16_t* kbase = Kl + (size_t)(b * 256) * D + h * 256; const bf16_t* vbase = Vl + (size_t)(b * 256) * D + h * 256;
        u32x4 st[4];
        const unsigned goff = (unsigned)(tid >> 5) * (D * 2) + (unsigned)(tid & 31) * 16u, loff = (unsigned)(tid >> 5) * 528u + (unsigned)(tid & 31) * 16u;
#define ATT_GLOAD(c) do { unsigned long long pu_ = uni64((unsigned long long)(((c) < 4 ? kbase : vbase) + (size_t)(64 * ((c) & 3)) * D)); asm volatile("" : "+s"(pu_)); const char* pc_ = (const char*)(const GAS char*)pu_; \
        _Pragma("unroll") for (int i_ = 0; i_ < 4; ++i_) st[i_] = *(const u32x4*)(pc_ + (size_t)(16 * i_) * D * 2 + goff); } while (0)
#define ATT_LSTORE(slot) do { _Pragma("unroll") for (int i_ = 0; i_ < 4; ++i_) *(LAS u32x4*)(lds + (slot) * ATT_SLOT + 16 * i_ * 528 + loff) = st[i_]; } while (0)
        f32x4 S[16], Oa[16]; bf16x8 Pf[8]; float inv = 0.f;
        const f32x4 zero4 = (f32x4){0.f, 0.f, 0.f, 0.f};
        if (ui == 1) {
            float p0[4], p1[4]; mx0 = -INFINITY; mx1 = -INFINITY;
#pragma unroll
            for (int i = 0; i < 4; ++i) { p0[i] = sc[lane + 64 * i]; p1[i] = sc[256 + lane + 64 * i]; mx0 = fmaxf(mx0, p0[i]); mx1 = fmaxf(mx1, p1[i]); }
#pragma unroll
            for (int o = 1; o < 64; o <<= 1) { mx0 = fmaxf(mx0, __shfl_xor(mx0, o)); mx1 = fmaxf(mx1, __shfl_xor(mx1, o)); }
            float sm0 = 0.f, sm1 = 0.f;
#pragma unroll
            for (int i = 0; i < 4; ++i) { sm0 += __builtin_amdgcn_exp2f(p0[i] - mx0); sm1 += __builtin_amdgcn_exp2f(p1[i] - mx1); }
            sm0 = wave_sum(sm0); sm1 = wave_sum(sm1);
            iv0 = 1.0f / sm0; iv1 = 1.0f / sm1;
        }
        ATT_GLOAD(0); ATT_LSTORE(0); __syncthreads();
#pragma unroll
        for (int c = 0; c < 8; ++c) {
            if (c < 7) ATT_GLOAD(c + 1);
            if (ui == 0) {
#pragma unroll
                for (int r = 0; r < 4; ++r) {
                    const int m = 32 * c + 4 * w + r;
                    const float d0 = wave_sum_dpp(dot4(sv[2 * r], q0)), d1 = wave_sum_dpp(dot4(sv[2 * r + 1], q1));
                    if (lane == 63) { sc[m] = d0; sc[256 + m] = d1; }
                }
                if (c < 7) FA_SLOAD(kp, c + 1); else FA_SLOAD(vp, 0);
            } else {
#pragma unroll
                for (int r = 0; r < 4; ++r) {
                    const int m = 32 * c + 4 * w + r;
                    const float p0 = __builtin_amdgcn_exp2f(sc[m] - mx0) * iv0, p1 = __builtin_amdgcn_exp2f(sc[256 + m] - mx1) * iv1;
                    a0 += sv[2 * r] * p0; a1 += sv[2 * r + 1] * p1;
                }
                if (c < 7) FA_SLOAD(vp, c + 1);
            }
            LAS unsigned char* slot = lds + (c & 1) * ATT_SLOT;
            if (c < 4) {
#pragma unroll
                for (int ml = 0; ml < 4; ++ml)
#pragma unroll
                    for (int ks = 0; ks < 8; ++ks) {
                        const bf16x8 Kf = *(LAS bf16x8*)(slot + (16 * ml + fr) * 528 + (32 * ks + 8 * fq) * 2);
                        S[4 * c + ml] = MFMA16(Kf, Qf[ks], ks == 0 ? zero4 : S[4 * c + ml]);
                    }
                if (c == 3) {
                    float mx = S[0][0];
#pragma unroll
                    for (int i = 0; i < 16; ++i) { mx = fmaxf(mx, fmaxf(fmaxf(S[i][0], S[i][1]), fmaxf(S[i][2], S[i][3]))); }
                    mx = fmaxf(mx, __shfl_xor(mx, 16)); mx = fmaxf(mx, __shfl_xor(mx, 32));
                    float sum = 0.f;
#pragma unroll
                    for (int i = 0; i < 16; ++i) {
#pragma unroll
                        for (int e = 0; e < 4; ++e) { S[i][e] = __builtin_amdgcn_exp2f(S[i][e] - mx); sum += S[i][e]; }
                    }
                    sum += __shfl_xor(sum, 16); sum += __shfl_xor(sum, 32);
                    inv = 1.0f / sum;
#pragma unroll
                    for (int a = 0; a < 8; ++a) {
                        u32x4 pw; pw.x = cvt_pk_bf16(S[2 * a][0], S[2 * a][1]); pw.y = cvt_pk_bf16(S[2 * a][2], S[2 * a][3]); pw.z = cvt_pk_bf16(S[2 * a + 1][0], S[2 * a + 1][1]); pw.w = cvt_pk_bf16(S[2 * a + 1][2], S[2 * a + 1][3]);
                        Pf[a] = __builtin_bit_cast(bf16x8, pw);
                    }
                }
            } else {
#pragma unroll
                for (int al = 0; al < 2; ++al)
#pragma unroll
                    for (int dt = 0; dt < 16; ++dt) {
                        LAS unsigned char* p = slot + (32 * al + 4 * fq + (fr >> 2)) * 528 + (16 * dt + 4 * (fr & 3)) * 2;
                        const bf16x8 Vf = tr_frag(p, p + 16 * 528);
                        Oa[dt] = MFMA16(Vf, Pf[2 * (c - 4) + al], (c == 4 && al == 0) ? zero4 : Oa[dt]);
                    }
            }
            if (c < 7) ATT_LSTORE((c + 1) & 1);
            __syncthreads();
        }
#pragma unroll
        for (int dt = 0; dt < 16; ++dt) *(u32x2*)(((bf16_t*)(F.ws + WS_O)) + rowq * D + h * 256 + 16 * dt + 4 * fq) = pack4(Oa[dt] * inv);
#undef ATT_GLOAD
#undef ATT_LSTORE
    }
#undef FA_SLOAD
    *(LAS f32x4*)(red + w * 512 + 4 * lane) = a0; *(LAS f32x4*)(red + w * 512 + 256 + 4 * lane) = a1;
    __syncthreads();
    {
        float o = 0.f;
#pragma unroll
        for (int ww = 0; ww < 8; ++ww) o += red[ww * 512 + tid];
        ((bf16_t*)(F.ws + WS_SO))[(size_t)sb * D + hp * 512 + tid] = (bf16_t)(cvt_pk_bf16(o, 0.f) & 0xffffu);
    }
    __syncthreads();
}
__device__ __forceinline__ void final_norm(Frame& F0) {
    Frame F = launder(F0);
    const int gw = F.bx * NWAVES + F.wave, NGW = F.G * NWAVES, lane = F.lane;
    f32x4 g[4];
#pragma unroll
    for (int jj = 0; jj < 4; ++jj) g[jj] = ((const f32x4*)FIN(24) + lane)[64 * jj];
    for (int m = gw; m < MP + MS; m += NGW) {
        f32x4 v[4]; float s = 0.f;
        if (m < MP) {
            const u32x2* src = (const u32x2*)(((bf16_t*)(F.ws + WS_XB)) + (size_t)m * D) + lane;
#pragma unroll
            for (int jj = 0; jj < 4; ++jj) v[jj] = unpack4(src[64 * jj]);
        } else {
            const f32x4* src = (const f32x4*)(((float*)(F.ws + WS_XS)) + (size_t)(m - MP) * D) + lane;
#pragma unroll
            for (int jj = 0; jj < 4; ++jj) v[jj] = src[64 * jj];
        }
#pragma unroll
        for (int jj = 0; jj < 4; ++jj) s += dot4(v[jj], v[jj]);
        float* dst = m < MP ? F.out + O_Y + (size_t)m * D : F.out + O_YS + (size_t)(m - MP) * D;
        const float rs = rsqrtf(wave_sum(s) * (1.0f / D) + EPS);
#pragma unroll
        for (int jj = 0; jj < 4; ++jj) ((f32x4*)dst + lane)[64 * jj] = v[jj] * rs * g[jj];
    }
}

struct Args { const float* in[25]; float* out; unsigned char* ws; int ph_lo, ph_hi; };
#define REP(bit) for (int rep_ = 0; rep_ < 1 + ((REP_MASK >> (bit)) & 1); ++rep_)
#ifndef MK_SPLIT
#define MK_SPLIT 0
#endif
__global__ void __launch_bounds__(NWAVES * 64, 2) fwd(Args args) {
    extern __shared__ __attribute__((aligned(16))) unsigned char lds_raw[];
    Frame F0;
    F0.lds = (LAS unsigned char*)lds_raw;
    F0.tid = threadIdx.x; F0.lane = F0.tid & 63; F0.wave = __builtin_amdgcn_readfirstlane(F0.tid >> 6); F0.G = gridDim.x; F0.bx = blockIdx.x;
    F0.in = (in_tab_t)__builtin_amdgcn_kernarg_segment_ptr();     F0.out = args.out; F0.ws = args.ws;
    for (int u = F0.tid; u < (LDS_BYTES - LDSCTL_OFF) / 4; u += NWAVES * 64) ((LAS unsigned*)(F0.lds + LDSCTL_OFF))[u] = 0u;
    __syncthreads();
    XcdBarrier bar; bar.bar = (unsigned*)(args.ws + WS_CTL) + CW_BAR; bar.x = 0; bar.st = nullptr;
    if (!MK_SPLIT) bar = xcd_barrier_post((unsigned*)(args.ws + WS_CTL) + CW_BAR, (volatile LAS unsigned*)(F0.lds + MISC_OFF) + 8);
    int ph = 0;
    const int lo = args.ph_lo, hi = args.ph_hi;
#define PH_BEGIN if (ph >= lo && ph < hi) { Frame F = launder(F0);
#define PH_END } { const bool both_ = (ph >= lo && ph + 1 < hi); ++ph; if (!MK_SPLIT && both_) { XcdBarrier b2_ = bar; unsigned long long bp_ = uni64((unsigned long long)bar.bar); unsigned bx_ = __builtin_amdgcn_readfirstlane(bar.x); asm volatile("" : "+s"(bp_), "+s"(bx_)); b2_.bar = (unsigned*)(GAS unsigned*)bp_; b2_.x = bx_; xcd_barrier(b2_); } }

    PH_BEGIN REP(0) { p0_prologue(F0); __syncthreads(); } PH_END
    PH_BEGIN {
        pg8::Gemm g{((bf16_t*)(F.ws + WS_MEMB)), ((bf16_t*)(F.ws + WS_WKV)), MMEM, 8192, D}; pg8::StaticOrder S; S.init(MMEM, 8192, F.G, (int)F.bx);
        EpiMemKV E{((float*)(F.ws + WS_SMALL + 65536)), F.out + O_MEMK, F.out + O_MEMV, ((bf16_t*)(F.ws + WS_KB)), ((bf16_t*)(F.ws + WS_VB))};
        REP(1) pg8::gemm_phase<EpiMemKV, pg8::StaticOrder, true, true>(F.lds, g, S, E);
    } PH_END
#pragma unroll 1
    for (int l = 0; l < DEPTH; ++l) {
        const int j = l >> 1;
        if ((l & 1) == 0) {
            PH_BEGIN {
                pg8::Gemm g{((bf16_t*)(F.ws + WS_XB)), ((bf16_t*)(F.ws + WS_AB1)) + (size_t)j * NAB * D, MP, NAB, D}; pg8::StaticOrder S; S.init(MP, NAB, F.G, (int)F.bx);
                EpiG1Even E{((float*)(F.ws + WS_RSQ)), ((bf16_t*)(F.ws + WS_Z)), ((float*)(F.ws + WS_VSQ)), F.out + O_POOLP + (size_t)j * 8 * 15 * 1024};
                REP(2) pg8::gemm_phase<EpiG1Even, pg8::StaticOrder, true, true>(F.lds, g, S, E);
                SEpiZ SE{((float*)(F.ws + WS_SMALL)), ((float*)(F.ws + WS_SZ)), 8192, 0};
                REP(3) skinny_gemm<SEpiZ>(F, ((bf16_t*)(F.ws + WS_XB)) + (size_t)MP * D, ((bf16_t*)(F.ws + WS_AB1)) + (size_t)j * NAB * D, NAB, D, SE);
            } PH_END
            PH_BEGIN {
                REP(4) for (int un = F.bx; un < 1024; un += F.G) { const int kind = un & 1, g = (un >> 1) & 3, n = un >> 3; if (kind == 0) sgu_unit(F, j, n, g); else pool_unit(F, j, n, g); }
                REP(5) for (int b = F.bx; b < MS; b += F.G) sample_mix_even(F, j, b);
            } PH_END
        } else {
            PH_BEGIN {
                pg8::Gemm g{((bf16_t*)(F.ws + WS_XB)), ((bf16_t*)(F.ws + WS_C1)) + (size_t)j * NC * D, MP, NC, D}; pg8::StaticOrder S; S.init(MP, NC, F.G, (int)F.bx);
                EpiG1Odd E{((float*)(F.ws + WS_RSQ)), ((bf16_t*)(F.ws + WS_A2)), FIN(18) + (size_t)j * 3 * 2048, F.out + O_CONVP + (size_t)j * 8 * 2 * 2048, ((float*)(F.ws + WS_SIDE)), (LAS float*)(F.lds + HALO_OFF)};
                REP(6) pg8::gemm_phase<EpiG1Odd, pg8::StaticOrder, true, true>(F.lds, g, S, E);
                SEpiZ SE{((float*)(F.ws + WS_SMALL)), ((float*)(F.ws + WS_SZ)), 8192, 1};
                REP(3) skinny_gemm<SEpiZ>(F, ((bf16_t*)(F.ws + WS_XB)) + (size_t)MP * D, ((bf16_t*)(F.ws + WS_C1)) + (size_t)j * NC * D, NC, D, SE);
            } PH_END
            PH_BEGIN {
                REP(5) for (int b = F.bx; b < MS; b += F.G) sample_conv_odd(F, j, b);
            } PH_END
        }
        PH_BEGIN {
            const bf16_t* W2 = ((l & 1) ? ((bf16_t*)(F.ws + WS_C2)) : ((bf16_t*)(F.ws + WS_AB2))) + (size_t)j * D * 2048;
            pg8::Gemm g{((bf16_t*)(F.ws + WS_A2)), W2, MP, D, 2048}; pg8::StaticOrder S; S.init(MP, D, F.G, (int)F.bx);
            if (l & 1) { Unit fu; for (int i = 0; S.next(i, fu); ++i) conv_fixup(((float*)(F.ws + WS_SIDE)), FIN(18) + (size_t)j * 3 * 2048, ((bf16_t*)(F.ws + WS_A2)), fu.pm, F.tid); asm volatile("s_waitcnt vmcnt(0)" ::: "memory"); __syncthreads(); }
            EpiRes E{((bf16_t*)(F.ws + WS_XB)), ((float*)(F.ws + WS_RSQ))};
            pg8::gemm_phase<EpiRes, pg8::StaticOrder, true, true>(F.lds, g, S, E);
            SEpiRes SE{((float*)(F.ws + WS_XS)), ((bf16_t*)(F.ws + WS_XB)) + (size_t)MP * D, ((float*)(F.ws + WS_SMALL))};
            skinny_gemm<SEpiRes>(F, ((bf16_t*)(F.ws + WS_SA2)), W2, D, 2048, SE);
        } PH_END
        PH_BEGIN {
            pg8::Gemm g{((bf16_t*)(F.ws + WS_XB)), ((bf16_t*)(F.ws + WS_WQ)) + (size_t)l * D * D, MP, D, D}; pg8::StaticOrder S; S.init(MP, D, F.G, (int)F.bx);
            EpiQ E{((float*)(F.ws + WS_RSQ)), ((bf16_t*)(F.ws + WS_Q))};
            REP(8) pg8::gemm_phase<EpiQ, pg8::StaticOrder, true, true>(F.lds, g, S, E);
            SEpiQ SE{((float*)(F.ws + WS_SMALL)), ((float*)(F.ws + WS_SQ))};
            REP(9) skinny_gemm<SEpiQ>(F, ((bf16_t*)(F.ws + WS_XB)) + (size_t)MP * D, ((bf16_t*)(F.ws + WS_WQ)) + (size_t)l * D * D, D, D, SE);
        } PH_END
        PH_BEGIN {
            if (F.G == 256) { REP(10) attn_fused(F, l); }
            else { attn_prompt(F, l); attn_sample(F, l); }
        } PH_END
        PH_BEGIN {
            pg8::Gemm g{((bf16_t*)(F.ws + WS_O)), ((bf16_t*)(F.ws + WS_WO)) + (size_t)l * D * D, MP, D, D}; pg8::StaticOrder S; S.init(MP, D, F.G, (int)F.bx);
            EpiRes E{((bf16_t*)(F.ws + WS_XB)), ((float*)(F.ws + WS_RSQ))};
            pg8::gemm_phase<EpiRes, pg8::StaticOrder, true, true>(F.lds, g, S, E);
            SEpiRes SE{((float*)(F.ws + WS_XS)), ((bf16_t*)(F.ws + WS_XB)) + (size_t)MP * D, ((float*)(F.ws + WS_SMALL))};
            skinny_gemm<SEpiRes>(F, ((bf16_t*)(F.ws + WS_SO)), ((bf16_t*)(F.ws + WS_WO)) + (size_t)l * D * D, D, D, SE);
        } PH_END
    }
    PH_BEGIN final_norm(F0); PH_END
#undef PH_BEGIN
#undef PH_END
}
constexpr int N_PHASES = 2 + 6 * DEPTH + 1;

extern "C" void kernel_launch(void* const* d_in, const int* in_sizes, int n_in, void* d_out, int out_size, void* d_ws, size_t ws_size, hipStream_t stream) {
    static int grid = 0;
    if (grid == 0) {
        if (n_in != 25 || in_sizes[0] != MP * D || (size_t)out_size != O_END || ws_size < WS_END) { fprintf(stderr, "kernel_launch: unexpected shapes (n_in %d, in0 %d, out %d, ws %zu); nothing launched\n", n_in, n_in > 0 ? in_sizes[0] : -1, out_size, ws_size); grid = -1; return; }
        int dev = 0, cus = 0, per_cu = 0;
        if (hipGetDevice(&dev) != hipSuccess || hipDeviceGetAttribute(&cus, hipDeviceAttributeMultiprocessorCount, dev) != hipSuccess) { fprintf(stderr, "kernel_launch: device query failed\n"); grid = -1; return; }
        if (hipFuncSetAttribute((const void*)fwd, hipFuncAttributeMaxDynamicSharedMemorySize, LDS_BYTES) != hipSuccess) { fprintf(stderr, "kernel_launch: hipFuncSetAttribute failed\n"); grid = -1; return; }
        if (hipOccupancyMaxActiveBlocksPerMultiprocessor(&per_cu, (const void*)fwd, NWAVES * 64, LDS_BYTES) != hipSuccess || per_cu < 1) fprintf(stderr, "kernel_launch: note: occupancy query reports %d workgroups per CU\n", per_cu);
        (void)hipGetLastError();
        grid = cus;
    }
    if (grid < 0) return;
    if (hipMemsetAsync((char*)d_ws + WS_CTL, 0, CTL_ZERO_BYTES, stream) != hipSuccess) { fprintf(stderr, "kernel_launch: memset failed\n"); return; }
    Args a{};
    for (int i = 0; i < 25; ++i) a.in[i] = (const float*)d_in[i];
    a.out = (float*)d_out; a.ws = (unsigned char*)d_ws;
#if MK_SPLIT
    for (int p = 0; p < N_PHASES; ++p) { a.ph_lo = p; a.ph_hi = p + 1; hipLaunchKernelGGL(fwd, dim3(grid), dim3(NWAVES * 64), LDS_BYTES, stream, a); }
#else
    a.ph_lo = 0; a.ph_hi = N_PHASES;
    hipLaunchKernelGGL(fwd, dim3(grid), dim3(NWAVES * 64), LDS_BYTES, stream, a);
#endif
    const hipError_t le = hipPeekAtLastError();
    if (le != hipSuccess) fprintf(stderr, "kernel_launch: launch failed: %s\n", hipGetErrorName(le));
}
```

Before: 2.349 ms.

## Restructure SGU/pool units into chunk loops, add XCD-aware virtual ids and rstd tables

Merges the per-group SGU and pool units into per-chunk routines that loop over the four groups, prefetching the next group's V rows and weights into registers while the current group computes. It adds a per-workgroup LDS table of row rstd values for the first GEMM tile, so epilogues skip repeated rstd16 reductions. It also adds an XCD-rank-based virtual block id for GEMM scheduling, replaces shuffles and threadIdx with ds_bpermute and mbcnt lane ids, switches the bf16 pack to a compiler builtin, and adds REP_MASK-gated probe code. The many simultaneous changes raise register pressure and correctness risk.

```diff
diff --git a/kernel.hip b/kernel.hip
--- a/kernel.hip
+++ b/kernel.hip
@@ -4,6 +4,7 @@
 #ifndef REP_MASK
 #define REP_MASK 0
 #endif
+__device__ __forceinline__ int hw_lane() { int l; asm volatile("v_mbcnt_lo_u32_b32 %0, -1, 0\n\tv_mbcnt_hi_u32_b32 %0, -1, %0" : "=v"(l)); return l; }
 namespace pg8 {
 #define PG8_LAS __attribute__((address_space(3)))
 typedef unsigned short bf16_t;
@@ -32,10 +33,11 @@
     __device__ __forceinline__ void done(const Unit&) const {}
 };
 
-__device__ __forceinline__ unsigned cvt_pk_bf16(float lo, float hi) { unsigned r; asm volatile("v_cvt_pk_bf16_f32 %0, %1, %2" : "=v"(r) : "v"(lo), "v"(hi)); return r; }
+typedef float f32x2cv __attribute__((ext_vector_type(2))); typedef __bf16 bf16x2cv __attribute__((ext_vector_type(2)));
+__device__ __forceinline__ unsigned cvt_pk_bf16(float lo, float hi) { const f32x2cv v = {lo, hi}; return __builtin_bit_cast(unsigned, __builtin_convertvector(v, bf16x2cv)); }
 template <class Epi, class Sched, bool ALIGN_EPI = false, bool SP2 = false>
-__device__ __forceinline__ void gemm_phase(PG8_LAS unsigned char* lds, const Gemm g, const Sched& S, const Epi& E) {
-    int tid_ = threadIdx.x; asm volatile("" : "+v"(tid_));
+__device__ __forceinline__ void gemm_phase(PG8_LAS unsigned char* lds, const Gemm g, const Sched& S, const Epi& E, const int wave_id) {
+    int tid_ = (wave_id << 6) | hw_lane(); asm volatile("" : "+v"(tid_));
     const int tid = tid_, wid = __builtin_amdgcn_readfirstlane(tid >> 6), lane = tid & 63, wr = wid >> 2, wc = wid & 3, fr = lane & 15, fq = lane >> 4;
     const int K = g.K, nt = K / BK;
     unsigned voffA[2], voffB[2];
@@ -184,11 +186,12 @@
 constexpr size_t WS_Q = 332 * MiB, WS_O = 364 * MiB;
 constexpr size_t WS_MEMB = 396 * MiB, WS_KB = 400 * MiB, WS_VB = 416 * MiB;
 constexpr size_t WS_XS = 432 * MiB, WS_SZ = 433 * MiB, WS_SA2 = 437 * MiB, WS_SQ = 438 * MiB, WS_SO = 439 * MiB, WS_SIDE = 440 * MiB  , WS_END = 444 * MiB;
-constexpr int CW_BAR = 4096;
-
-constexpr int RING_BYTES = 131072, LDSCTL_OFF = RING_BYTES, MISC_OFF = LDSCTL_OFF + 320, HALO_OFF = RING_BYTES + 1024  , LDS_BYTES = 147456;
+constexpr int CW_BAR = 4096, CW_RANK = 8192;
+
+constexpr int RING_BYTES = 131072, LDSCTL_OFF = RING_BYTES, MISC_OFF = LDSCTL_OFF + 320, HALO_OFF = RING_BYTES + 1024  , RSTD_OFF = HALO_OFF + 8192  , LDS_BYTES = 147456;
 
 #define LDS_WAIT() asm volatile("s_waitcnt lgkmcnt(0)" ::: "memory")
+#define LDS_BARRIER() asm volatile("s_waitcnt lgkmcnt(0)\n\ts_barrier" ::: "memory")
 
 #define XB_TMO      128
 #define XB_XCNT(j)  (256  + 64 * (j))
@@ -206,13 +209,14 @@
     if ((++_sp & 255u) == 0u) { if (xb_ld(&(bar)[XB_TMO])) break; if (_sp > XB_SPIN_CAP) { atomicAdd(&(bar)[XB_TMO], 1u); break; } } } } while (0)
 
 struct XcdBarrier {
+    int wave;
     unsigned* bar; unsigned x;
     volatile LAS unsigned* st;
 };
 
-__device__ __forceinline__ XcdBarrier xcd_barrier_post(unsigned* bar, volatile LAS unsigned* st) {
-    XcdBarrier b; b.bar = bar; b.x = xb_xcc_id(); b.st = st;
-    if (threadIdx.x == 0) (void)xb_add(&bar[XB_XCNT(b.x)], 1u);
+__device__ __forceinline__ XcdBarrier xcd_barrier_post(unsigned* bar, volatile LAS unsigned* st, int wave) {
+    XcdBarrier b; b.wave = wave; b.bar = bar; b.x = xb_xcc_id(); b.st = st;
+    if (b.wave == 0 && hw_lane() == 0) (void)xb_add(&bar[XB_XCNT(b.x)], 1u);
     return b;
 }
 __device__ __forceinline__ void xcd_barrier_complete(unsigned* bar, unsigned x, unsigned& nloc, unsigned& nx) {
@@ -232,7 +236,7 @@
 __device__ __forceinline__ void xcd_barrier(const XcdBarrier& b) {
     asm volatile("s_waitcnt vmcnt(0)" ::: "memory");
     __syncthreads();
-    if (threadIdx.x == 0) {
+    if (b.wave == 0 && hw_lane() == 0) {
         unsigned* bar = b.bar;
         __builtin_amdgcn_s_waitcnt(0);
         unsigned nloc = b.st[0], nx = b.st[1];
@@ -262,7 +266,7 @@
 typedef __attribute__((address_space(4))) const fptr_t* in_tab_t;
 struct Frame {
     LAS unsigned char* lds;
-    int tid, lane, wave, G, bx;
+    int tid, lane, wave, G, bx, vid;
     in_tab_t in;
     float* out;
     unsigned char* ws;
@@ -270,19 +274,22 @@
 __device__ __forceinline__ unsigned long long uni64(unsigned long long v) { const unsigned lo = __builtin_amdgcn_readfirstlane((unsigned)v), hi = __builtin_amdgcn_readfirstlane((unsigned)(v >> 32)); return ((unsigned long long)hi << 32) | lo; }
 __device__ __forceinline__ Frame launder(const Frame& F0) {
     Frame F = F0;
-    int g_ = __builtin_amdgcn_readfirstlane(F0.G), b_ = __builtin_amdgcn_readfirstlane(F0.bx);
+    int wv_ = __builtin_amdgcn_readfirstlane(F0.wave);
+    int ln_ = hw_lane();
+    int g_ = __builtin_amdgcn_readfirstlane(F0.G), b_ = __builtin_amdgcn_readfirstlane(F0.bx), v_ = __builtin_amdgcn_readfirstlane(F0.vid);
     unsigned long long w_ = uni64((unsigned long long)F0.ws), o_ = uni64((unsigned long long)F0.out), i_ = uni64((unsigned long long)F0.in);
-    asm volatile("" : "+v"(F.tid), "+s"(g_), "+s"(b_), "+s"(w_), "+s"(o_), "+s"(i_));
-    F.G = g_; F.bx = b_; F.ws = (unsigned char*)(GAS unsigned char*)w_; F.out = (float*)(GAS float*)o_; F.in = (in_tab_t)i_;
-    F.lane = F.tid & 63; F.wave = __builtin_amdgcn_readfirstlane(F.tid >> 6);
+    asm volatile("" : "+v"(ln_), "+s"(wv_), "+s"(g_), "+s"(b_), "+s"(v_), "+s"(w_), "+s"(o_), "+s"(i_));
+    F.tid = (wv_ << 6) | ln_; F.G = g_; F.bx = b_; F.vid = v_; F.ws = (unsigned char*)(GAS unsigned char*)w_; F.out = (float*)(GAS float*)o_; F.in = (in_tab_t)i_;
+    F.lane = ln_; F.wave = wv_;
     return F;
 }
 #define FIN(k) ((const float*)(const GAS float*)(F.in[k]))
 
 
-__device__ __forceinline__ float wave_sum(float v) {
-#pragma unroll
-    for (int o = 1; o < 64; o <<= 1) v += __shfl_xor(v, o);
+__device__ __forceinline__ float shx(float v, int mask, int lane) { return __builtin_bit_cast(float, __builtin_amdgcn_ds_bpermute((lane ^ mask) << 2, __builtin_bit_cast(int, v))); }
+__device__ __forceinline__ float wave_sum(float v, int lane) {
+#pragma unroll
+    for (int o = 1; o < 64; o <<= 1) v += shx(v, o, lane);
     return v;
 }
 __device__ __forceinline__ float silu_f(float x) { return x * __builtin_amdgcn_rcpf(1.f + __builtin_amdgcn_exp2f(-1.4426950408889634f * x)); }
@@ -318,9 +325,13 @@
     return base + ch;
 }
 
+__device__ __forceinline__ void rstd_table(const float* rsq, int pm, LAS float* tab, int tid) {
+    if (tid < 256) tab[tid] = rstd16(rsq + ((size_t)pm * 256 + tid) * 16);
+    LDS_BARRIER();
+}
 struct EpiG1Even {
     static constexpr bool PERM = true, AFTER_DRAIN = false, REP_EPI = (REP_MASK >> 12) & 1;
-    const float* rsq; bf16_t* Z; float* vsq; float* pool_out;
+    const float* rsq; bf16_t* Z; float* vsq; float* pool_out; LAS const float* rtab; int pm0;
     __device__ __forceinline__ void operator()(const f32x4 (&acc)[2][2][4][2], const Unit& u, int wr, int wc, int fr_, int fq_) const {
         int fr = fr_, fq = fq_; asm volatile("" : "+v"(fr), "+v"(fq));
         const int tile = u.pn, cw = wc * 32 + 8 * fq;
@@ -329,7 +340,7 @@
 #pragma unroll
             for (int m = 0; m < 4; ++m) {
                 const int row = u.pm * 256 + ai * 128 + wr * 64 + m * 16 + fr;
-                const float rs = rstd16(rsq + (size_t)row * 16);
+                const float rs = u.pm == pm0 ? rtab[ai * 128 + wr * 64 + m * 16 + fr] : rstd16(rsq + (size_t)row * 16);
                 if (tile < 12) {
                     const int kind = tile >> 2;
                     bf16_t* dst = Z + (size_t)kind * MP * D + (size_t)row * D + (tile & 3) * 256 + cw;
@@ -345,7 +356,7 @@
                             *(f32x4*)po = v0; *(f32x4*)(po + 4) = v1;
                         }
                     }
-                    if (kind == 2) { ss += __shfl_xor(ss, 16); ss += __shfl_xor(ss, 32); if (fq == 0) vsq[(size_t)row * 16 + (tile - 8) * 4 + wc] = ss; }
+                    if (kind == 2) { ss += shx(ss, 16, 16 * fq + fr); ss += shx(ss, 32, 16 * fq + fr); if (fq == 0) vsq[(size_t)row * 16 + (tile - 8) * 4 + wc] = ss; }
                 } else {
                     const int cb = tile - 12;
                     bf16_t* dst = Z + (size_t)3 * MP * D + (size_t)row * D + cb * 128 + cw;
@@ -359,7 +370,7 @@
 __device__ __forceinline__ float dpp_shr2(float old, float v) { return __builtin_bit_cast(float, __builtin_amdgcn_update_dpp(__builtin_bit_cast(int, old), __builtin_bit_cast(int, v), 0x112, 0xf, 0xf, false)); }
 struct EpiG1Odd {
     static constexpr bool PERM = true, AFTER_DRAIN = false, REP_EPI = false;
-    const float* rsq; bf16_t* A2; const float* cw; float* conv_out; float* side; LAS float* halo;
+    const float* rsq; bf16_t* A2; const float* cw; float* conv_out; float* side; LAS float* halo; LAS const float* rtab; int pm0;
     __device__ __forceinline__ void operator()(const f32x4 (&acc)[2][2][4][2], const Unit& u, int wr, int wc, int fr_, int fq_) const {
         int fr = fr_, fq = fq_; asm volatile("" : "+v"(fr), "+v"(fq));
         const int chl = wc * 16 + 4 * fq, ch = u.pn * 64 + chl;
@@ -370,7 +381,7 @@
 #pragma unroll
             for (int m = 0; m < 4; ++m) {
                 const int rb = 8 * ai + 4 * wr + m, row = u.pm * 256 + 16 * rb + fr;
-                const float rs = rstd16(rsq + (size_t)row * 16); rsv[ai][m] = rs;
+                const float rs = u.pm == pm0 ? rtab[16 * rb + fr] : rstd16(rsq + (size_t)row * 16); rsv[ai][m] = rs;
                 e[ai][m] = (acc[ai][0][m][0] * rs) * (acc[ai][0][m][1] * rs);
                 if (fr >= 14) *(LAS f32x4*)(halo + (rb * 2 + (fr - 14)) * 64 + chl) = e[ai][m];
                 if (m & 1) asm volatile("" ::: "memory");
@@ -431,14 +442,30 @@
                     f32x4 r0, r1; unpack8(wv, r0, r1);
                     ss += dot4(r0, r0) + dot4(r1, r1);
                 }
-                ss += __shfl_xor(ss, 16); ss += __shfl_xor(ss, 32);
+                ss += shx(ss, 16, 16 * fq + fr); ss += shx(ss, 32, 16 * fq + fr);
                 if (fq == 0) rsq[(size_t)row * 16 + u.pn * 4 + wc] = ss;
+            }
+    }
+};
+struct EpiProbe {
+    static constexpr bool PERM = true, AFTER_DRAIN = false, REP_EPI = false;
+    bf16_t* O; int ldc;
+    __device__ __forceinline__ void operator()(const f32x4 (&acc)[2][2][4][2], const Unit& u, int wr, int wc, int fr_, int fq_) const {
+        int fr = fr_, fq = fq_; asm volatile("" : "+v"(fr), "+v"(fq));
+        const int cw = wc * 32 + 8 * fq;
+#pragma unroll
+        for (int ai = 0; ai < 2; ++ai)
+#pragma unroll
+            for (int m = 0; m < 4; ++m) {
+                const int row = u.pm * 256 + ai * 128 + wr * 64 + m * 16 + fr;
+#pragma unroll
+                for (int bj = 0; bj < 2; ++bj) *(u32x4*)(O + (size_t)row * ldc + u.pn * 256 + bj * 128 + cw) = pack8(acc[ai][bj][m][0], acc[ai][bj][m][1]);
             }
     }
 };
 struct EpiQ {
     static constexpr bool PERM = true, AFTER_DRAIN = false, REP_EPI = false;
-    const float* rsq; bf16_t* Q;
+    const float* rsq; bf16_t* Q; LAS const float* rtab; int pm0;
     __device__ __forceinline__ void operator()(const f32x4 (&acc)[2][2][4][2], const Unit& u, int wr, int wc, int fr_, int fq_) const {
         int fr = fr_, fq = fq_; asm volatile("" : "+v"(fr), "+v"(fq));
         const int cw = wc * 32 + 8 * fq;
@@ -447,7 +474,7 @@
 #pragma unroll
             for (int m = 0; m < 4; ++m) {
                 const int row = u.pm * 256 + ai * 128 + wr * 64 + m * 16 + fr;
-                const float rs = rstd16(rsq + (size_t)row * 16);
+                const float rs = u.pm == pm0 ? rtab[ai * 128 + wr * 64 + m * 16 + fr] : rstd16(rsq + (size_t)row * 16);
 #pragma unroll
                 for (int bj = 0; bj < 2; ++bj) *(u32x4*)(Q + (size_t)row * D + u.pn * 256 + bj * 128 + cw) = pack8(acc[ai][bj][m][0] * rs, acc[ai][bj][m][1] * rs);
             }
@@ -506,7 +533,7 @@
     f32x4 v[4]; float s = 0.f;
 #pragma unroll
     for (int jj = 0; jj < 4; ++jj) { v[jj] = xr[64 * jj]; s += dot4(v[jj], v[jj]); }
-    s = wave_sum(s);
+    s = wave_sum(s, lane);
     u32x2* o8 = (u32x2*)dst + lane;
 #pragma unroll
     for (int jj = 0; jj < 4; ++jj) o8[64 * jj] = pack4(v[jj]);
@@ -558,109 +585,146 @@
 #define MFMA16(a, b, c) __builtin_amdgcn_mfma_f32_16x16x32_bf16((a), (b), (c), 0, 0, 0)
 
 constexpr int SGU_AS = 0, SGU_VS = 34816, SGU_RV = 34816 + 67584;
-__device__ __forceinline__ void sgu_unit(Frame& F0, int j, int n, int g) {
+__device__ __forceinline__ void sgu_chunk(Frame& F0, int j, int n) {
     Frame F = launder(F0);
     LAS unsigned char* lds = F.lds;
     const int tid = F.tid, lane = F.lane, w = F.wave, fr = lane & 15, fq = lane >> 4, row0 = n * 128;
     LAS float* rvs = (LAS float*)(lds + SGU_RV);
     if (tid < 128) rvs[tid] = rstd16(((float*)(F.ws + WS_VSQ)) + (size_t)(row0 + tid) * 16);
-    const bf16_t* ZV = ((bf16_t*)(F.ws + WS_Z)) + (size_t)2 * MP * D;
-#pragma unroll
-    for (int i = 0; i < 8; ++i) {
-        const int idx = tid + 512 * i, s = idx >> 5, c8 = idx & 31;
-        *(LAS u32x4*)(lds + SGU_VS + s * 528 + c8 * 16) = *(const u32x4*)(ZV + (size_t)(row0 + s) * D + g * 256 + c8 * 8);
-    }
-    __syncthreads();
-    const float* wg = FIN(13) + (size_t)(j * 4 + g) * 16384;
-#pragma unroll
-    for (int i = 0; i < 4; ++i) {
-        const int idx = tid + 512 * i, t = idx >> 4, s0 = (idx & 15) * 8;
-        const f32x4 a = *(const f32x4*)(wg + t * 128 + s0), b = *(const f32x4*)(wg + t * 128 + s0 + 4);
-        float v[8];
-#pragma unroll
-        for (int e = 0; e < 4; ++e) { v[e] = (s0 + e <= t) ? a[e] * rvs[s0 + e] : 0.f; v[4 + e] = (s0 + 4 + e <= t) ? b[e] * rvs[s0 + 4 + e] : 0.f; }
-        u32x4 o; o.x = cvt_pk_bf16(v[0], v[1]); o.y = cvt_pk_bf16(v[2], v[3]); o.z = cvt_pk_bf16(v[4], v[5]); o.w = cvt_pk_bf16(v[6], v[7]);
-        *(LAS u32x4*)(lds + SGU_AS + t * 272 + s0 * 2) = o;
-    }
-    __syncthreads();
+    const bf16_t* ZV = ((bf16_t*)(F.ws + WS_Z)) + (size_t)2 * MP * D + (size_t)row0 * D;
+    const bf16_t* ZUG = ((bf16_t*)(F.ws + WS_Z)) + (size_t)3 * MP * D + (size_t)row0 * D;
+    bf16_t* A2 = ((bf16_t*)(F.ws + WS_A2)) + (size_t)row0 * 2048 + 1024;
+    const unsigned voff = (unsigned)(tid >> 5) * (D * 2) + (unsigned)(tid & 31) * 16u;
+    const unsigned woff = (unsigned)(tid >> 4) * 512u + (unsigned)(tid & 15) * 32u;
+    const int wt_t = tid >> 4, wt_s0 = (tid & 15) * 8;
+    const unsigned aoff = (unsigned)(tid >> 5) * 4096u + (unsigned)(tid & 31) * 16u;
+    u32x4 vt[8]; f32x4 wt[8];
+#define SGU_LOAD(g_) do { const char* vb_ = (const char*)(ZV + (g_) * 256); const char* wb_ = (const char*)(FIN(13) + (size_t)(j * 4 + (g_)) * 16384); \
+        _Pragma("unroll") for (int i_ = 0; i_ < 8; ++i_) vt[i_] = *(const u32x4*)(vb_ + (size_t)(16 * i_) * D * 2 + voff); \
+        _Pragma("unroll") for (int i_ = 0; i_ < 4; ++i_) { wt[2 * i_] = *(const f32x4*)(wb_ + (size_t)(32 * i_) * 512 + woff); wt[2 * i_ + 1] = *(const f32x4*)(wb_ + (size_t)(32 * i_) * 512 + woff + 16); } } while (0)
+    SGU_LOAD(0);
+    LDS_BARRIER();
+#pragma unroll 1
+    for (int g = 0; g < 4; ++g) {
+#pragma unroll
+        for (int i = 0; i < 8; ++i) *(LAS u32x4*)(lds + SGU_VS + ((tid >> 5) + 16 * i) * 528 + (tid & 31) * 16) = vt[i];
+#pragma unroll
+        for (int i = 0; i < 4; ++i) {
+            const int t = wt_t + 32 * i; float v[8];
+#pragma unroll
+            for (int e = 0; e < 4; ++e) { v[e] = (wt_s0 + e <= t) ? wt[2 * i][e] * rvs[wt_s0 + e] : 0.f; v[4 + e] = (wt_s0 + 4 + e <= t) ? wt[2 * i + 1][e] * rvs[wt_s0 + 4 + e] : 0.f; }
+            u32x4 o; o.x = cvt_pk_bf16(v[0], v[1]); o.y = cvt_pk_bf16(v[2], v[3]); o.z = cvt_pk_bf16(v[4], v[5]); o.w = cvt_pk_bf16(v[6], v[7]);
+            *(LAS u32x4*)(lds + SGU_AS + t * 272 + wt_s0 * 2) = o;
+        }
+        LDS_BARRIER();
+        if (g < 3) SGU_LOAD(g + 1);
+        const int cg = g * 256 + 32 * w + 4 * fq;
+        const unsigned lo_in = (unsigned)fr * (D * 2) + (unsigned)(32 * w + 4 * fq) * 2u, lo_out = (unsigned)fr * 4096u + (unsigned)(32 * w + 4 * fq) * 2u;
+        u32x2 ugr[2][8];
+#pragma unroll
+        for (int nt = 0; nt < 2; ++nt)
+#pragma unroll
+            for (int mt = 0; mt < 8; ++mt) ugr[nt][mt] = *(const u32x2*)((const char*)(ZUG + (size_t)(16 * mt) * D + g * 256 + 16 * nt) + lo_in);
+        f32x4 acc[8][2];
+#pragma unroll
+        for (int mt = 0; mt < 8; ++mt) { acc[mt][0] = (f32x4){0.f, 0.f, 0.f, 0.f}; acc[mt][1] = (f32x4){0.f, 0.f, 0.f, 0.f}; }
+#pragma unroll
+        for (int ks = 0; ks < 4; ++ks) {
+            bf16x8 Bf[2];
+#pragma unroll
+            for (int nt = 0; nt < 2; ++nt) {
+                LAS unsigned char* p = lds + SGU_VS + (32 * ks + 8 * fq + (fr >> 2)) * 528 + (32 * w + 16 * nt + 4 * (fr & 3)) * 2;
+                Bf[nt] = tr_frag(p, p + 4 * 528);
+            }
+#pragma unroll
+            for (int mt = 0; mt < 8; ++mt) {
+                if (32 * ks <= 16 * mt + 15) {
+                    const bf16x8 Af = *(LAS bf16x8*)(lds + SGU_AS + (16 * mt + fr) * 272 + (32 * ks + 8 * fq) * 2);
+                    acc[mt][0] = MFMA16(Bf[0], Af, acc[mt][0]); acc[mt][1] = MFMA16(Bf[1], Af, acc[mt][1]);
+                }
+            }
+        }
+#pragma unroll
+        for (int nt = 0; nt < 2; ++nt) {
+            const int c = cg + 16 * nt;
+            const f32x4 gg = *(const f32x4*)(FIN(15) + j * 1024 + c);
+#pragma unroll
+            for (int mt = 0; mt < 8; ++mt) {
+                const int t = 16 * mt + fr;
+                const float bb = FIN(14)[(j * 4 + g) * 128 + t];
+                *(u32x2*)((char*)(A2 + (size_t)(16 * mt) * 2048 + g * 256 + 16 * nt) + lo_out) = pack4(unpack4(ugr[nt][mt]) * (acc[mt][nt] * gg + bb));
+            }
+        }
+        LDS_BARRIER();
+    }
+#undef SGU_LOAD
+}
+template <int WIN> __device__ __forceinline__ void pool_load(const bf16_t* xau  , unsigned lo  , int pos0, u32x4 (&xr)[WIN + 7]) {
+#pragma unroll
+    for (int i = 0; i < WIN + 7; ++i) { const int rr = i - (WIN - 1); xr[i] = (u32x4){0u, 0u, 0u, 0u}; if (pos0 + rr >= 0) xr[i] = *(const u32x4*)((const char*)(xau + (ptrdiff_t)rr * D) + lo); }
+}
+template <int WIN> __device__ __forceinline__ void pool_build(const u32x4 (&xr)[WIN + 7], int pos0, LAS unsigned char* dst  ) {
+    f32x4 S0 = (f32x4){0.f, 0.f, 0.f, 0.f}, S1 = S0;
+#pragma unroll
+    for (int i = 0; i < WIN - 1; ++i) { f32x4 a, b; unpack8(xr[i], a, b); S0 += a; S1 += b; }
+#pragma unroll
+    for (int r = 0; r < 8; ++r) {
+        f32x4 a, b; unpack8(xr[WIN - 1 + r], a, b); S0 += a; S1 += b;
+        const int cnt = (pos0 + r + 1) < WIN ? (pos0 + r + 1) : WIN; const float ic = 1.0f / (float)cnt;
+        *(LAS u32x4*)(dst + r * 528) = pack8(S0 * ic - a, S1 * ic - b);
+        f32x4 c, d; unpack8(xr[r], c, d); S0 -= c; S1 -= d;
+    }
+}
+__device__ __forceinline__ void pool_mma_epi(Frame& F, int j, int g, int row0, const bf16_t* ZSGA, bf16_t* A2, LAS unsigned char* lds, int w, int fr, int fq) {
+    const int cg = g * 256 + 32 * w + 4 * fq;
+    const unsigned lo_in = (unsigned)fr * (D * 2) + (unsigned)(32 * w + 4 * fq) * 2u, lo_out = (unsigned)fr * 4096u + (unsigned)(32 * w + 4 * fq) * 2u, lo_pm = (unsigned)(32 * w + fr) * 512u + (unsigned)fq * 16u;
+    u32x2 sgr[2][8];
+#pragma unroll
+    for (int nt = 0; nt < 2; ++nt)
+#pragma unroll
+        for (int mt = 0; mt < 8; ++mt) sgr[nt][mt] = *(const u32x2*)((const char*)(ZSGA + (size_t)(16 * mt) * D + g * 256 + 16 * nt) + lo_in);
     f32x4 acc[8][2];
 #pragma unroll
     for (int mt = 0; mt < 8; ++mt) { acc[mt][0] = (f32x4){0.f, 0.f, 0.f, 0.f}; acc[mt][1] = (f32x4){0.f, 0.f, 0.f, 0.f}; }
-#pragma unroll
-    for (int ks = 0; ks < 4; ++ks) {
-        bf16x8 Bf[2];
-#pragma unroll
-        for (int nt = 0; nt < 2; ++nt) {
-            LAS unsigned char* p = lds + SGU_VS + (32 * ks + 8 * fq + (fr >> 2)) * 528 + (32 * w + 16 * nt + 4 * (fr & 3)) * 2;
-            Bf[nt] = tr_frag(p, p + 4 * 528);
-        }
+    const bf16_t* pm = ((bf16_t*)(F.ws + WS_PMT)) + (size_t)(j * 4 + g) * 65536;
+#pragma unroll
+    for (int ks = 0; ks < 8; ++ks) {
+        const bf16x8 B0 = *(const bf16x8*)((const char*)(pm + 32 * ks) + lo_pm), B1 = *(const bf16x8*)((const char*)(pm + 16 * 256 + 32 * ks) + lo_pm);
 #pragma unroll
         for (int mt = 0; mt < 8; ++mt) {
-            if (32 * ks <= 16 * mt + 15) {
-                const bf16x8 Af = *(LAS bf16x8*)(lds + SGU_AS + (16 * mt + fr) * 272 + (32 * ks + 8 * fq) * 2);
-                acc[mt][0] = MFMA16(Bf[0], Af, acc[mt][0]); acc[mt][1] = MFMA16(Bf[1], Af, acc[mt][1]);
-            }
-        }
-    }
-    const bf16_t* ZUG = ((bf16_t*)(F.ws + WS_Z)) + (size_t)3 * MP * D;
+            const bf16x8 Af = *(LAS bf16x8*)(lds + (16 * mt + fr) * 528 + (32 * ks + 8 * fq) * 2);
+            acc[mt][0] = MFMA16(B0, Af, acc[mt][0]); acc[mt][1] = MFMA16(B1, Af, acc[mt][1]);
+        }
+    }
 #pragma unroll
     for (int nt = 0; nt < 2; ++nt) {
-        const int c = g * 256 + 32 * w + 16 * nt + 4 * fq;
-        const f32x4 gg = *(const f32x4*)(FIN(15) + j * 1024 + c);
-#pragma unroll
-        for (int mt = 0; mt < 8; ++mt) {
-            const int t = 16 * mt + fr;
-            const float bb = FIN(14)[(j * 4 + g) * 128 + t];
-            const f32x4 ug = unpack4(*(const u32x2*)(ZUG + (size_t)(row0 + t) * D + c));
-            *(u32x2*)(((bf16_t*)(F.ws + WS_A2)) + (size_t)(row0 + t) * 2048 + 1024 + c) = pack4(ug * (acc[mt][nt] * gg + bb));
-        }
-    }
-    __syncthreads();
-}
-__device__ __forceinline__ void pool_unit(Frame& F0, int j, int n, int g) {
+        const int c = cg + 16 * nt;
+        const f32x4 ps = *(const f32x4*)(FIN(12) + j * 1024 + c);
+#pragma unroll
+        for (int mt = 0; mt < 8; ++mt) *(u32x2*)((char*)(A2 + (size_t)(16 * mt) * 2048 + g * 256 + 16 * nt) + lo_out) = pack4(acc[mt][nt] * ps * unpack4(sgr[nt][mt]));
+    }
+}
+__device__ __forceinline__ void pool_chunk(Frame& F0, int j, int n) {
     Frame F = launder(F0);
     LAS unsigned char* lds = F.lds;
     const int tid = F.tid, lane = F.lane, w = F.wave, fr = lane & 15, fq = lane >> 4, row0 = n * 128;
-    {
-        const int cb = tid & 31, t0 = (tid >> 5) * 8, win = 2 << g, pos0 = (row0 & 2047) + t0;
-        const bf16_t* xa = ((bf16_t*)(F.ws + WS_Z)) + (size_t)(row0 + t0) * D + g * 256 + cb * 8;
-        f32x4 S0 = (f32x4){0.f, 0.f, 0.f, 0.f}, S1 = S0;
-        for (int i = 1; i < win; ++i) if (pos0 - i >= 0) { f32x4 a, b; unpack8(*(const u32x4*)(xa - (size_t)i * D), a, b); S0 += a; S1 += b; }
-#pragma unroll
-        for (int r = 0; r < 8; ++r) {
-            f32x4 a, b; unpack8(*(const u32x4*)(xa + (size_t)r * D), a, b); S0 += a; S1 += b;
-            const int cnt = (pos0 + r + 1) < win ? (pos0 + r + 1) : win; const float ic = 1.0f / (float)cnt;
-            *(LAS u32x4*)(lds + (t0 + r) * 528 + cb * 16) = pack8(S0 * ic - a, S1 * ic - b);
-            if (pos0 + r - (win - 1) >= 0) { f32x4 c, d; unpack8(*(const u32x4*)(xa + ((ptrdiff_t)r - (win - 1)) * D), c, d); S0 -= c; S1 -= d; }
-        }
-    }
-    __syncthreads();
-    f32x4 acc[8][2];
-#pragma unroll
-    for (int mt = 0; mt < 8; ++mt) { acc[mt][0] = (f32x4){0.f, 0.f, 0.f, 0.f}; acc[mt][1] = (f32x4){0.f, 0.f, 0.f, 0.f}; }
-    const bf16_t* pm = ((bf16_t*)(F.ws + WS_PMT)) + (size_t)(j * 4 + g) * 65536 + (size_t)(32 * w + fr) * 256 + 8 * fq;
-#pragma unroll
-    for (int ks = 0; ks < 8; ++ks) {
-        const bf16x8 B0 = *(const bf16x8*)(pm + 32 * ks), B1 = *(const bf16x8*)(pm + 16 * 256 + 32 * ks);
-#pragma unroll
-        for (int mt = 0; mt < 8; ++mt) {
-            const bf16x8 Af = *(LAS bf16x8*)(lds + (16 * mt + fr) * 528 + (32 * ks + 8 * fq) * 2);
-            acc[mt][0] = MFMA16(B0, Af, acc[mt][0]); acc[mt][1] = MFMA16(B1, Af, acc[mt][1]);
-        }
-    }
-    const bf16_t* ZSGA = ((bf16_t*)(F.ws + WS_Z)) + (size_t)1 * MP * D;
-#pragma unroll
-    for (int nt = 0; nt < 2; ++nt) {
-        const int c = g * 256 + 32 * w + 16 * nt + 4 * fq;
-        const f32x4 ps = *(const f32x4*)(FIN(12) + j * 1024 + c);
-#pragma unroll
-        for (int mt = 0; mt < 8; ++mt) {
-            const int t = 16 * mt + fr;
-            const f32x4 sg = unpack4(*(const u32x2*)(ZSGA + (size_t)(row0 + t) * D + c));
-            *(u32x2*)(((bf16_t*)(F.ws + WS_A2)) + (size_t)(row0 + t) * 2048 + c) = pack4(acc[mt][nt] * ps * sg);
-        }
-    }
-    __syncthreads();
+    const int cb = tid & 31, t0 = (tid >> 5) * 8, pos0 = (row0 & 2047) + t0;
+    const bf16_t* xa = ((bf16_t*)(F.ws + WS_Z)) + (size_t)row0 * D; const unsigned xlo = (unsigned)(t0 * D + cb * 8) * 2u;
+    const bf16_t* ZSGA = ((bf16_t*)(F.ws + WS_Z)) + (size_t)1 * MP * D + (size_t)row0 * D;
+    bf16_t* A2 = ((bf16_t*)(F.ws + WS_A2)) + (size_t)row0 * 2048;
+    LAS unsigned char* dst = lds + t0 * 528 + cb * 16;
+    u32x4 x0[2 + 7]; pool_load<2>(xa, xlo, pos0, x0);
+    pool_build<2>(x0, pos0, dst); LDS_BARRIER();
+    u32x4 x1[4 + 7]; pool_load<4>(xa + 256, xlo, pos0, x1);
+    pool_mma_epi(F, j, 0, row0, ZSGA, A2, lds, w, fr, fq); LDS_BARRIER();
+    pool_build<4>(x1, pos0, dst); LDS_BARRIER();
+    u32x4 x2[8 + 7]; pool_load<8>(xa + 512, xlo, pos0, x2);
+    pool_mma_epi(F, j, 1, row0, ZSGA, A2, lds, w, fr, fq); LDS_BARRIER();
+    pool_build<8>(x2, pos0, dst); LDS_BARRIER();
+    pool_mma_epi(F, j, 2, row0, ZSGA, A2, lds, w, fr, fq); LDS_BARRIER();
+    u32x4 x3[16 + 7]; pool_load<16>(xa + 768, xlo, pos0, x3);
+    pool_build<16>(x3, pos0, dst); LDS_BARRIER();
+    pool_mma_epi(F, j, 3, row0, ZSGA, A2, lds, w, fr, fq); LDS_BARRIER();
 }
 constexpr int ATT_SLOT = 64 * 528;
 __device__ __forceinline__ void attn_prompt(Frame& F0, int layer) {
@@ -698,14 +762,14 @@
                     float mx = S[0][0];
 #pragma unroll
                     for (int i = 0; i < 16; ++i) { mx = fmaxf(mx, fmaxf(fmaxf(S[i][0], S[i][1]), fmaxf(S[i][2], S[i][3]))); }
-                    mx = fmaxf(mx, __shfl_xor(mx, 16)); mx = fmaxf(mx, __shfl_xor(mx, 32));
+                    mx = fmaxf(mx, shx(mx, 16, lane)); mx = fmaxf(mx, shx(mx, 32, lane));
                     float sum = 0.f;
 #pragma unroll
                     for (int i = 0; i < 16; ++i) {
 #pragma unroll
                         for (int e = 0; e < 4; ++e) { S[i][e] = __builtin_amdgcn_exp2f(S[i][e] - mx); sum += S[i][e]; }
                     }
-                    sum += __shfl_xor(sum, 16); sum += __shfl_xor(sum, 32);
+                    sum += shx(sum, 16, lane); sum += shx(sum, 32, lane);
                     inv = 1.0f / sum;
 #pragma unroll
                     for (int a = 0; a < 8; ++a) {
@@ -778,7 +842,8 @@
     __device__ __forceinline__ void operator()(int row, int strip, int col, f32x4 s0, f32x4 s1) const {
         float* p = xs + (size_t)row * D + col; const f32x4 o0 = *(const f32x4*)p + s0, o1 = *(const f32x4*)(p + 4) + s1;
         *(f32x4*)p = o0; *(f32x4*)(p + 4) = o1; *(u32x4*)(xb + (size_t)row * D + col) = pack8(o0, o1);
-        float ss = dot4(o0, o0) + dot4(o1, o1); ss += __shfl_xor(ss, 1); ss += __shfl_xor(ss, 2);
+        const int ln = ((row & 15) << 2) | ((col >> 3) & 3);
+        float ss = dot4(o0, o0) + dot4(o1, o1); ss += shx(ss, 1, ln); ss += shx(ss, 2, ln);
         if ((col & 31) == 0) rsqs[row * 32 + strip] = ss;
     }
 };
@@ -796,7 +861,7 @@
     float vv[2], ss = 0.f;
 #pragma unroll
     for (int k = 0; k < 2; ++k) { vv[k] = z[3072 + tid + 512 * k]; ss += vv[k] * vv[k]; }
-    ss = wave_sum(ss); if (lane == 0) red[w] = ss;
+    ss = wave_sum(ss, lane); if (lane == 0) red[w] = ss;
 #pragma unroll
     for (int k = 0; k < 2; ++k) {
         const int c = tid + 512 * k, g = c >> 8, win = 2 << g; const float xa = z[c];
@@ -858,7 +923,7 @@
         for (int mi = 0; mi < 32; ++mi) {
             const int m = 32 * w + mi;
             const f32x4 k0 = __builtin_nontemporal_load((const f32x4*)(kp + (size_t)m * 1024)), k1 = __builtin_nontemporal_load((const f32x4*)(kp + (size_t)m * 1024 + 256));
-            const float d0 = wave_sum(dot4(k0, q0)), d1 = wave_sum(dot4(k1, q1));
+            const float d0 = wave_sum(dot4(k0, q0), lane), d1 = wave_sum(dot4(k1, q1), lane);
             if (lane == 0) { sc[m] = d0; sc[256 + m] = d1; }
         }
         __syncthreads();
@@ -866,11 +931,11 @@
 #pragma unroll
         for (int i = 0; i < 4; ++i) { p0[i] = sc[lane + 64 * i]; p1[i] = sc[256 + lane + 64 * i]; mx0 = fmaxf(mx0, p0[i]); mx1 = fmaxf(mx1, p1[i]); }
 #pragma unroll
-        for (int o = 1; o < 64; o <<= 1) { mx0 = fmaxf(mx0, __shfl_xor(mx0, o)); mx1 = fmaxf(mx1, __shfl_xor(mx1, o)); }
+        for (int o = 1; o < 64; o <<= 1) { mx0 = fmaxf(mx0, shx(mx0, o, lane)); mx1 = fmaxf(mx1, shx(mx1, o, lane)); }
         float sm0 = 0.f, sm1 = 0.f;
 #pragma unroll
         for (int i = 0; i < 4; ++i) { p0[i] = __builtin_amdgcn_exp2f(p0[i] - mx0); p1[i] = __builtin_amdgcn_exp2f(p1[i] - mx1); sm0 += p0[i]; sm1 += p1[i]; }
-        sm0 = wave_sum(sm0); sm1 = wave_sum(sm1);
+        sm0 = wave_sum(sm0, lane); sm1 = wave_sum(sm1, lane);
         const float i0 = 1.0f / sm0, i1 = 1.0f / sm1;
         __syncthreads();
         if (w == 0) {
@@ -944,11 +1009,11 @@
 #pragma unroll
             for (int i = 0; i < 4; ++i) { p0[i] = sc[lane + 64 * i]; p1[i] = sc[256 + lane + 64 * i]; mx0 = fmaxf(mx0, p0[i]); mx1 = fmaxf(mx1, p1[i]); }
 #pragma unroll
-            for (int o = 1; o < 64; o <<= 1) { mx0 = fmaxf(mx0, __shfl_xor(mx0, o)); mx1 = fmaxf(mx1, __shfl_xor(mx1, o)); }
+            for (int o = 1; o < 64; o <<= 1) { mx0 = fmaxf(mx0, shx(mx0, o, lane)); mx1 = fmaxf(mx1, shx(mx1, o, lane)); }
             float sm0 = 0.f, sm1 = 0.f;
 #pragma unroll
             for (int i = 0; i < 4; ++i) { sm0 += __builtin_amdgcn_exp2f(p0[i] - mx0); sm1 += __builtin_amdgcn_exp2f(p1[i] - mx1); }
-            sm0 = wave_sum(sm0); sm1 = wave_sum(sm1);
+            sm0 = wave_sum(sm0, lane); sm1 = wave_sum(sm1, lane);
             iv0 = 1.0f / sm0; iv1 = 1.0f / sm1;
         }
         ATT_GLOAD(0); ATT_LSTORE(0); __syncthreads();
@@ -985,14 +1050,14 @@
                     float mx = S[0][0];
 #pragma unroll
                     for (int i = 0; i < 16; ++i) { mx = fmaxf(mx, fmaxf(fmaxf(S[i][0], S[i][1]), fmaxf(S[i][2], S[i][3]))); }
-                    mx = fmaxf(mx, __shfl_xor(mx, 16)); mx = fmaxf(mx, __shfl_xor(mx, 32));
+                    mx = fmaxf(mx, shx(mx, 16, lane)); mx = fmaxf(mx, shx(mx, 32, lane));
                     float sum = 0.f;
 #pragma unroll
                     for (int i = 0; i < 16; ++i) {
 #pragma unroll
                         for (int e = 0; e < 4; ++e) { S[i][e] = __builtin_amdgcn_exp2f(S[i][e] - mx); sum += S[i][e]; }
                     }
-                    sum += __shfl_xor(sum, 16); sum += __shfl_xor(sum, 32);
+                    sum += shx(sum, 16, lane); sum += shx(sum, 32, lane);
                     inv = 1.0f / sum;
 #pragma unroll
                     for (int a = 0; a < 8; ++a) {
@@ -1049,7 +1114,7 @@
 #pragma unroll
         for (int jj = 0; jj < 4; ++jj) s += dot4(v[jj], v[jj]);
         float* dst = m < MP ? F.out + O_Y + (size_t)m * D : F.out + O_YS + (size_t)(m - MP) * D;
-        const float rs = rsqrtf(wave_sum(s) * (1.0f / D) + EPS);
+        const float rs = rsqrtf(wave_sum(s, lane) * (1.0f / D) + EPS);
 #pragma unroll
         for (int jj = 0; jj < 4; ++jj) ((f32x4*)dst + lane)[64 * jj] = v[jj] * rs * g[jj];
     }
@@ -1057,6 +1122,9 @@
 
 struct Args { const float* in[25]; float* out; unsigned char* ws; int ph_lo, ph_hi; };
 #define REP(bit) for (int rep_ = 0; rep_ < 1 + ((REP_MASK >> (bit)) & 1); ++rep_)
+#ifndef XCD_VID
+#define XCD_VID 0
+#endif
 #ifndef MK_SPLIT
 #define MK_SPLIT 0
 #endif
@@ -1068,39 +1136,72 @@
     F0.in = (in_tab_t)__builtin_amdgcn_kernarg_segment_ptr();     F0.out = args.out; F0.ws = args.ws;
     for (int u = F0.tid; u < (LDS_BYTES - LDSCTL_OFF) / 4; u += NWAVES * 64) ((LAS unsigned*)(F0.lds + LDSCTL_OFF))[u] = 0u;
     __syncthreads();
-    XcdBarrier bar; bar.bar = (unsigned*)(args.ws + WS_CTL) + CW_BAR; bar.x = 0; bar.st = nullptr;
-    if (!MK_SPLIT) bar = xcd_barrier_post((unsigned*)(args.ws + WS_CTL) + CW_BAR, (volatile LAS unsigned*)(F0.lds + MISC_OFF) + 8);
+    XcdBarrier bar; bar.wave = F0.wave; bar.bar = (unsigned*)(args.ws + WS_CTL) + CW_BAR; bar.x = 0; bar.st = nullptr;
+    if (!MK_SPLIT) bar = xcd_barrier_post((unsigned*)(args.ws + WS_CTL) + CW_BAR, (volatile LAS unsigned*)(F0.lds + MISC_OFF) + 8, F0.wave);
+    unsigned* rankw = (unsigned*)(args.ws + WS_CTL) + CW_RANK;
+    const unsigned my_xcc = xb_xcc_id();
+    unsigned my_rank = 0u;
+    if (F0.tid == 0) ((volatile LAS unsigned*)(F0.lds + MISC_OFF))[12] = __hip_atomic_fetch_add(rankw + 64 * my_xcc, 1u, __ATOMIC_RELAXED, __HIP_MEMORY_SCOPE_AGENT);
+    __syncthreads();
+    my_rank = __builtin_amdgcn_readfirstlane(((volatile LAS unsigned*)(F0.lds + MISC_OFF))[12]);
+    F0.vid = F0.bx;
     int ph = 0;
     const int lo = args.ph_lo, hi = args.ph_hi;
 #define PH_BEGIN if (ph >= lo && ph < hi) { Frame F = launder(F0);
-#define PH_END } { const bool both_ = (ph >= lo && ph + 1 < hi); ++ph; if (!MK_SPLIT && both_) { XcdBarrier b2_ = bar; unsigned long long bp_ = uni64((unsigned long long)bar.bar); unsigned bx_ = __builtin_amdgcn_readfirstlane(bar.x); asm volatile("" : "+s"(bp_), "+s"(bx_)); b2_.bar = (unsigned*)(GAS unsigned*)bp_; b2_.x = bx_; xcd_barrier(b2_); } }
+#define PH_END } { const bool both_ = (ph >= lo && ph + 1 < hi); ++ph; if (!MK_SPLIT && both_) { XcdBarrier b2_ = bar; unsigned long long bp_ = uni64((unsigned long long)bar.bar); unsigned bx_ = __builtin_amdgcn_readfirstlane(bar.x); int bw_ = __builtin_amdgcn_readfirstlane(bar.wave); asm volatile("" : "+s"(bp_), "+s"(bx_), "+s"(bw_)); b2_.bar = (unsigned*)(GAS unsigned*)bp_; b2_.x = bx_; b2_.wave = bw_; xcd_barrier(b2_); } }
 
     PH_BEGIN REP(0) { p0_prologue(F0); __syncthreads(); } PH_END
+    if (!MK_SPLIT && lo == 0) {
+        unsigned nx = 0u, xi = 0u; bool even = (F0.G % 8) == 0;
+        for (unsigned jx = 0; jx < 16; ++jx) { const unsigned c_ = __hip_atomic_load(rankw + 64 * jx, __ATOMIC_RELAXED, __HIP_MEMORY_SCOPE_AGENT); if (c_) { if (c_ != (unsigned)F0.G / 8u) even = false; if (jx < my_xcc) ++xi; ++nx; } }
+        if (XCD_VID && even && nx == 8u) F0.vid = (int)(my_rank * 8u + xi);
+        if (((REP_MASK >> 18) & 1) && !(even && nx == 8u && (unsigned)(F0.bx % 8) == xi) && F0.tid == 0) F0.out[O_YS + F0.bx] = __builtin_nanf("");
+        F0.vid = __builtin_amdgcn_readfirstlane(F0.vid);
+    }
     PH_BEGIN {
-        pg8::Gemm g{((bf16_t*)(F.ws + WS_MEMB)), ((bf16_t*)(F.ws + WS_WKV)), MMEM, 8192, D}; pg8::StaticOrder S; S.init(MMEM, 8192, F.G, (int)F.bx);
+        if ((REP_MASK >> 17) & 1) {
+            f32x4 pa[8]; bf16x8 pb = (bf16x8){(short)F.tid, 1, 2, 3, 4, 5, 6, 7};
+#pragma unroll
+            for (int i = 0; i < 8; ++i) pa[i] = (f32x4){(float)F.tid, 1.f, 2.f, (float)i};
+#pragma unroll 1
+            for (int it = 0; it < 512; ++it) {
+#pragma unroll
+                for (int r = 0; r < 4; ++r)
+#pragma unroll
+                    for (int i = 0; i < 8; ++i) pa[i] = MFMA16(pb, pb, pa[i]);
+            }
+            float sacc = 0.f;
+#pragma unroll
+            for (int i = 0; i < 8; ++i) sacc += pa[i][0] + pa[i][3];
+            if (sacc == 12345.678f) ((float*)(F.ws + WS_Z))[F.tid] = sacc;
+        }
+        if ((REP_MASK >> 15) & 3) { pg8::Gemm gp{((bf16_t*)(F.ws + WS_XB)), ((bf16_t*)(F.ws + WS_C1)), MP, NC, ((REP_MASK >> 15) & 1) ? 1024 : 512}; pg8::StaticOrder Sp; Sp.init(MP, NC, F.G, (int)F.vid); EpiProbe Ep{((bf16_t*)(F.ws + WS_Z)), NC}; pg8::gemm_phase<EpiProbe, pg8::StaticOrder, true, true>(F.lds, gp, Sp, Ep, F.wave); }
+        pg8::Gemm g{((bf16_t*)(F.ws + WS_MEMB)), ((bf16_t*)(F.ws + WS_WKV)), MMEM, 8192, D}; pg8::StaticOrder S; S.init(MMEM, 8192, F.G, (int)F.vid);
         EpiMemKV E{((float*)(F.ws + WS_SMALL + 65536)), F.out + O_MEMK, F.out + O_MEMV, ((bf16_t*)(F.ws + WS_KB)), ((bf16_t*)(F.ws + WS_VB))};
-        REP(1) pg8::gemm_phase<EpiMemKV, pg8::StaticOrder, true, true>(F.lds, g, S, E);
+        REP(1) pg8::gemm_phase<EpiMemKV, pg8::StaticOrder, true, true>(F.lds, g, S, E, F.wave);
     } PH_END
 #pragma unroll 1
     for (int l = 0; l < DEPTH; ++l) {
         const int j = l >> 1;
         if ((l & 1) == 0) {
             PH_BEGIN {
-                pg8::Gemm g{((bf16_t*)(F.ws + WS_XB)), ((bf16_t*)(F.ws + WS_AB1)) + (size_t)j * NAB * D, MP, NAB, D}; pg8::StaticOrder S; S.init(MP, NAB, F.G, (int)F.bx);
-                EpiG1Even E{((float*)(F.ws + WS_RSQ)), ((bf16_t*)(F.ws + WS_Z)), ((float*)(F.ws + WS_VSQ)), F.out + O_POOLP + (size_t)j * 8 * 15 * 1024};
-                REP(2) pg8::gemm_phase<EpiG1Even, pg8::StaticOrder, true, true>(F.lds, g, S, E);
+                pg8::Gemm g{((bf16_t*)(F.ws + WS_XB)), ((bf16_t*)(F.ws + WS_AB1)) + (size_t)j * NAB * D, MP, NAB, D}; pg8::StaticOrder S; S.init(MP, NAB, F.G, (int)F.vid);
+                Unit u0{0, 0}; S.next(0, u0); rstd_table(((float*)(F.ws + WS_RSQ)), u0.pm, (LAS float*)(F.lds + RSTD_OFF), F.tid);
+                EpiG1Even E{((float*)(F.ws + WS_RSQ)), ((bf16_t*)(F.ws + WS_Z)), ((float*)(F.ws + WS_VSQ)), F.out + O_POOLP + (size_t)j * 8 * 15 * 1024, (LAS const float*)(F.lds + RSTD_OFF), u0.pm};
+                REP(2) pg8::gemm_phase<EpiG1Even, pg8::StaticOrder, true, true>(F.lds, g, S, E, F.wave);
                 SEpiZ SE{((float*)(F.ws + WS_SMALL)), ((float*)(F.ws + WS_SZ)), 8192, 0};
                 REP(3) skinny_gemm<SEpiZ>(F, ((bf16_t*)(F.ws + WS_XB)) + (size_t)MP * D, ((bf16_t*)(F.ws + WS_AB1)) + (size_t)j * NAB * D, NAB, D, SE);
             } PH_END
             PH_BEGIN {
-                REP(4) for (int un = F.bx; un < 1024; un += F.G) { const int kind = un & 1, g = (un >> 1) & 3, n = un >> 3; if (kind == 0) sgu_unit(F, j, n, g); else pool_unit(F, j, n, g); }
+                REP(4) for (int un = F.bx; un < 256; un += F.G) { if ((un & 1) == 0) sgu_chunk(F, j, un >> 1); else pool_chunk(F, j, un >> 1); }
                 REP(5) for (int b = F.bx; b < MS; b += F.G) sample_mix_even(F, j, b);
             } PH_END
         } else {
             PH_BEGIN {
-                pg8::Gemm g{((bf16_t*)(F.ws + WS_XB)), ((bf16_t*)(F.ws + WS_C1)) + (size_t)j * NC * D, MP, NC, D}; pg8::StaticOrder S; S.init(MP, NC, F.G, (int)F.bx);
-                EpiG1Odd E{((float*)(F.ws + WS_RSQ)), ((bf16_t*)(F.ws + WS_A2)), FIN(18) + (size_t)j * 3 * 2048, F.out + O_CONVP + (size_t)j * 8 * 2 * 2048, ((float*)(F.ws + WS_SIDE)), (LAS float*)(F.lds + HALO_OFF)};
-                REP(6) pg8::gemm_phase<EpiG1Odd, pg8::StaticOrder, true, true>(F.lds, g, S, E);
+                pg8::Gemm g{((bf16_t*)(F.ws + WS_XB)), ((bf16_t*)(F.ws + WS_C1)) + (size_t)j * NC * D, MP, NC, D}; pg8::StaticOrder S; S.init(MP, NC, F.G, (int)F.vid);
+                Unit u0{0, 0}; S.next(0, u0); rstd_table(((float*)(F.ws + WS_RSQ)), u0.pm, (LAS float*)(F.lds + RSTD_OFF), F.tid);
+                EpiG1Odd E{((float*)(F.ws + WS_RSQ)), ((bf16_t*)(F.ws + WS_A2)), FIN(18) + (size_t)j * 3 * 2048, F.out + O_CONVP + (size_t)j * 8 * 2 * 2048, ((float*)(F.ws + WS_SIDE)), (LAS float*)(F.lds + HALO_OFF), (LAS const float*)(F.lds + RSTD_OFF), u0.pm};
+                REP(6) pg8::gemm_phase<EpiG1Odd, pg8::StaticOrder, true, true>(F.lds, g, S, E, F.wave);
                 SEpiZ SE{((float*)(F.ws + WS_SMALL)), ((float*)(F.ws + WS_SZ)), 8192, 1};
                 REP(3) skinny_gemm<SEpiZ>(F, ((bf16_t*)(F.ws + WS_XB)) + (size_t)MP * D, ((bf16_t*)(F.ws + WS_C1)) + (size_t)j * NC * D, NC, D, SE);
             } PH_END
@@ -1110,17 +1211,18 @@
         }
         PH_BEGIN {
             const bf16_t* W2 = ((l & 1) ? ((bf16_t*)(F.ws + WS_C2)) : ((bf16_t*)(F.ws + WS_AB2))) + (size_t)j * D * 2048;
-            pg8::Gemm g{((bf16_t*)(F.ws + WS_A2)), W2, MP, D, 2048}; pg8::StaticOrder S; S.init(MP, D, F.G, (int)F.bx);
+            pg8::Gemm g{((bf16_t*)(F.ws + WS_A2)), W2, MP, D, 2048}; pg8::StaticOrder S; S.init(MP, D, F.G, (int)F.vid);
             if (l & 1) { Unit fu; for (int i = 0; S.next(i, fu); ++i) conv_fixup(((float*)(F.ws + WS_SIDE)), FIN(18) + (size_t)j * 3 * 2048, ((bf16_t*)(F.ws + WS_A2)), fu.pm, F.tid); asm volatile("s_waitcnt vmcnt(0)" ::: "memory"); __syncthreads(); }
             EpiRes E{((bf16_t*)(F.ws + WS_XB)), ((float*)(F.ws + WS_RSQ))};
-            pg8::gemm_phase<EpiRes, pg8::StaticOrder, true, true>(F.lds, g, S, E);
+            pg8::gemm_phase<EpiRes, pg8::StaticOrder, true, true>(F.lds, g, S, E, F.wave);
             SEpiRes SE{((float*)(F.ws + WS_XS)), ((bf16_t*)(F.ws + WS_XB)) + (size_t)MP * D, ((float*)(F.ws + WS_SMALL))};
             skinny_gemm<SEpiRes>(F, ((bf16_t*)(F.ws + WS_SA2)), W2, D, 2048, SE);
         } PH_END
         PH_BEGIN {
-            pg8::Gemm g{((bf16_t*)(F.ws + WS_XB)), ((bf16_t*)(F.ws + WS_WQ)) + (size_t)l * D * D, MP, D, D}; pg8::StaticOrder S; S.init(MP, D, F.G, (int)F.bx);
-            EpiQ E{((float*)(F.ws + WS_RSQ)), ((bf16_t*)(F.ws + WS_Q))};
-            REP(8) pg8::gemm_phase<EpiQ, pg8::StaticOrder, true, true>(F.lds, g, S, E);
+            pg8::Gemm g{((bf16_t*)(F.ws + WS_XB)), ((bf16_t*)(F.ws + WS_WQ)) + (size_t)l * D * D, MP, D, D}; pg8::StaticOrder S; S.init(MP, D, F.G, (int)F.vid);
+            Unit u0{0, 0}; S.next(0, u0); rstd_table(((float*)(F.ws + WS_RSQ)), u0.pm, (LAS float*)(F.lds + RSTD_OFF), F.tid);
+            EpiQ E{((float*)(F.ws + WS_RSQ)), ((bf16_t*)(F.ws + WS_Q)), (LAS const float*)(F.lds + RSTD_OFF), u0.pm};
+            REP(8) pg8::gemm_phase<EpiQ, pg8::StaticOrder, true, true>(F.lds, g, S, E, F.wave);
             SEpiQ SE{((float*)(F.ws + WS_SMALL)), ((float*)(F.ws + WS_SQ))};
             REP(9) skinny_gemm<SEpiQ>(F, ((bf16_t*)(F.ws + WS_XB)) + (size_t)MP * D, ((bf16_t*)(F.ws + WS_WQ)) + (size_t)l * D * D, D, D, SE);
         } PH_END
@@ -1129,9 +1231,9 @@
             else { attn_prompt(F, l); attn_sample(F, l); }
         } PH_END
         PH_BEGIN {
-            pg8::Gemm g{((bf16_t*)(F.ws + WS_O)), ((bf16_t*)(F.ws + WS_WO)) + (size_t)l * D * D, MP, D, D}; pg8::StaticOrder S; S.init(MP, D, F.G, (int)F.bx);
+            pg8::Gemm g{((bf16_t*)(F.ws + WS_O)), ((bf16_t*)(F.ws + WS_WO)) + (size_t)l * D * D, MP, D, D}; pg8::StaticOrder S; S.init(MP, D, F.G, (int)F.vid);
             EpiRes E{((bf16_t*)(F.ws + WS_XB)), ((float*)(F.ws + WS_RSQ))};
-            pg8::gemm_phase<EpiRes, pg8::StaticOrder, true, true>(F.lds, g, S, E);
+            pg8::gemm_phase<EpiRes, pg8::StaticOrder, true, true>(F.lds, g, S, E, F.wave);
             SEpiRes SE{((float*)(F.ws + WS_XS)), ((bf16_t*)(F.ws + WS_XB)) + (size_t)MP * D, ((float*)(F.ws + WS_SMALL))};
             skinny_gemm<SEpiRes>(F, ((bf16_t*)(F.ws + WS_SO)), ((bf16_t*)(F.ws + WS_WO)) + (size_t)l * D * D, D, D, SE);
         } PH_END
```

After: 2.282 ms. 2.8% less time.
